# Performance work log

Hardware: AMD Instinct MI355X
Metric: run time of the kernel (lower is better)

## Reference

```python
"""Hybrid post-norm (DeepNorm) decoder trunk: DEPTH layers, each a single parallel-branch mixer sub-layer.

Inputs:  x (BATCH, SEQ, D_MODEL) float32 residual stream, mem (BATCH, 256, D_MODEL) float32 memory tokens,
         positions (BATCH, SEQ) int32 absolute positions (used by the partial rotary only),
         plus per-layer parameters stacked on a leading DEPTH axis.
Output:  (BATCH, SEQ, D_MODEL).

Per layer: one combined input projection -> four branches [S5 diagonal SSM | DSA top-k sparse attention |
Mamba-2 SSD | memory cross-attention], each multiplied by its own SiLU gate path, projected to D_MODEL,
merged by per-channel sigmoid gates, one output projection, then x <- LayerNorm(alpha * x + out).
"""
import math
import jax, jax.numpy as jnp
from jax import lax
import numpy as np

D_MODEL = 2048
BATCH = 2
SEQ = 16384
DEPTH = 2

S5_WIDTH = D_MODEL // 4
S5_GROUP = 16
S5_GROUPS = S5_WIDTH // S5_GROUP
S5_STATE = 64
HEAD_DIM = 64
ATTN_HEADS = 8
ATTN_KV_HEADS = 2
ATTN_WIDTH = ATTN_HEADS * HEAD_DIM
IDX_HEADS = 4
IDX_DIM = 64
TOPK_MAX = 256
Q_BLOCK = 128
SSD_WIDTH = D_MODEL // 2
SSD_HEAD_DIM = 64
SSD_HEADS = SSD_WIDTH // SSD_HEAD_DIM
SSD_GROUPS = 2
SSD_STATE = 128
SSD_CONV = 4
SSD_CHUNK = 128
SSD_XBC = SSD_WIDTH + 2 * SSD_GROUPS * SSD_STATE
MEM_LEN = 256
MEM_HEADS = 4
MEM_WIDTH = MEM_HEADS * HEAD_DIM
N_BRANCH = 4
ROPE_THETA = 500000.0
ROPE_DIM = HEAD_DIM // 4
DEEPNORM_ALPHA = (2 * DEPTH) ** 0.25
DEEPNORM_BETA = (8 * DEPTH) ** -0.25
LN_EPS = 1e-5
RMS_EPS = 1e-5

SPLITS = (
    ('s5_u', S5_WIDTH), ('s5_z', S5_WIDTH),
    ('att_q', ATTN_WIDTH), ('att_k', ATTN_KV_HEADS * HEAD_DIM), ('att_v', ATTN_KV_HEADS * HEAD_DIM), ('att_z', ATTN_WIDTH),
    ('idx_q', IDX_HEADS * IDX_DIM), ('idx_k', IDX_DIM), ('idx_w', IDX_HEADS),
    ('ssd_z', SSD_WIDTH), ('ssd_xbc', SSD_XBC), ('ssd_dt', SSD_HEADS),
    ('mem_q', MEM_WIDTH), ('mem_z', MEM_WIDTH),
    ('gates', N_BRANCH * D_MODEL),
)
IN_WIDTH = sum(w for _, w in SPLITS)


def split_columns(h):
    offs = np.cumsum([w for _, w in SPLITS])[:-1].tolist()
    return dict(zip([n for n, _ in SPLITS], jnp.split(h, offs, axis=-1)))


def layer_norm(x, g, b):
    xf = x.astype(jnp.float32)
    mu = jnp.mean(xf, -1, keepdims=True)
    var = jnp.mean(jnp.square(xf - mu), -1, keepdims=True)
    return ((xf - mu) * lax.rsqrt(var + LN_EPS) * g + b).astype(x.dtype)


def partial_rope(x, pos):
    half = ROPE_DIM // 2
    inv = ROPE_THETA ** (-jnp.arange(half, dtype=jnp.float32) * 2.0 / ROPE_DIM)
    ang = pos.astype(jnp.float32)[:, :, None, None] * inv
    cos, sin = jnp.cos(ang), jnp.sin(ang)
    xr = x[..., :ROPE_DIM].astype(jnp.float32)
    x1, x2 = xr[..., :half], xr[..., half:]
    rot = jnp.concatenate([x1 * cos - x2 * sin, x2 * cos + x1 * sin], -1).astype(x.dtype)
    return jnp.concatenate([rot, x[..., ROPE_DIM:]], -1)


def _complex_affine_combine(e1, e2):
    a1r, a1i, b1r, b1i = e1
    a2r, a2i, b2r, b2i = e2
    ar = a2r * a1r - a2i * a1i
    ai = a2r * a1i + a2i * a1r
    br = a2r * b1r - a2i * b1i + b2r
    bi = a2r * b1i + a2i * b1r + b2i
    return (ar, ai, br, bi)


def s5_mixer(u, lam_re, lam_im, log_dt, b_re, b_im, c_re, c_im, d_skip, w_glu, b_glu):
    bsz, L, _ = u.shape
    f32 = jnp.float32
    uf = u.reshape(bsz, L, S5_GROUPS, S5_GROUP).astype(f32)
    dt = jnp.exp(log_dt.astype(f32))[:, None]
    lr, li = lam_re.astype(f32), lam_im.astype(f32)
    mag = jnp.exp(lr * dt)
    ar, ai = mag * jnp.cos(li * dt), mag * jnp.sin(li * dt)
    den = lr * lr + li * li
    nr, ni = ar - 1.0, ai
    fr, fi = (nr * lr + ni * li) / den, (ni * lr - nr * li) / den
    bbr = fr[..., None] * b_re - fi[..., None] * b_im
    bbi = fr[..., None] * b_im + fi[..., None] * b_re
    bu_r = jnp.einsum('blgh,gph->blgp', uf, bbr.astype(f32))
    bu_i = jnp.einsum('blgh,gph->blgp', uf, bbi.astype(f32))
    a_r = jnp.broadcast_to(ar, bu_r.shape)
    a_i = jnp.broadcast_to(ai, bu_r.shape)
    _, _, s_r, s_i = lax.associative_scan(_complex_affine_combine, (a_r, a_i, bu_r, bu_i), axis=1)
    y = (jnp.einsum('blgp,ghp->blgh', s_r, c_re.astype(f32))
         - jnp.einsum('blgp,ghp->blgh', s_i, c_im.astype(f32))
         + d_skip.astype(f32) * uf)
    y = jax.nn.gelu(y.reshape(bsz, L, S5_WIDTH))
    y = y * jax.nn.sigmoid(y @ w_glu.astype(f32) + b_glu.astype(f32))
    return y.astype(u.dtype)


def dsa_attention(q, k, v, qi, ki, wi):
    bsz, L = q.shape[:2]
    f32 = jnp.float32
    topk = min(TOPK_MAX, L // 4)
    nb = L // Q_BLOCK
    grp = ATTN_HEADS // ATTN_KV_HEADS
    key_pos = jnp.arange(L)
    kif = ki.astype(f32)

    def blockify(t):
        return jnp.moveaxis(t.reshape((bsz, nb, Q_BLOCK) + t.shape[2:]), 1, 0)

    def block(args):
        qb, qib, wib, start = args
        qpos = start + jnp.arange(Q_BLOCK)
        visible = key_pos[None, :] <= qpos[:, None]
        s = jax.nn.relu(jnp.einsum('bqhd,bsd->bqhs', qib.astype(f32), kif))
        score = jnp.einsum('bqhs,bqh->bqs', s, wib.astype(f32))
        score = jnp.where(visible[None], score, -jnp.inf)
        _, sel = lax.top_k(score, topk)
        valid = sel <= qpos[None, :, None]
        kg = jax.vmap(lambda kk, ii: kk[ii])(k, sel)
        vg = jax.vmap(lambda vv, ii: vv[ii])(v, sel)
        qg = qb.reshape(bsz, Q_BLOCK, ATTN_KV_HEADS, grp, HEAD_DIM)
        logits = jnp.einsum('bqgjd,bqkgd->bqgjk', qg, kg).astype(f32) * (HEAD_DIM ** -0.5)
        logits = jnp.where(valid[:, :, None, None, :], logits, -jnp.inf)
        p = jax.nn.softmax(logits, axis=-1).astype(vg.dtype)
        o = jnp.einsum('bqgjk,bqkgd->bqgjd', p, vg)
        return o.reshape(bsz, Q_BLOCK, ATTN_WIDTH)

    starts = jnp.arange(nb) * Q_BLOCK
    out = lax.map(block, (blockify(q), blockify(qi), blockify(wi), starts))
    return jnp.moveaxis(out, 0, 1).reshape(bsz, L, ATTN_WIDTH)


def causal_depthwise_conv(x, w, b):
    y = lax.conv_general_dilated(x, w[:, None, :].astype(x.dtype), window_strides=(1,),
                                 padding=[(SSD_CONV - 1, 0)], dimension_numbers=('NWC', 'WIO', 'NWC'),
                                 feature_group_count=x.shape[-1])
    return y + b


def ssd_mixer(z, xbc, dt_raw, conv_w, conv_b, dt_bias, a_log, d_skip, norm_g):
    bsz, L, _ = xbc.shape
    f32 = jnp.float32
    hpg = SSD_HEADS // SSD_GROUPS
    nc = L // SSD_CHUNK
    xbc = jax.nn.silu(causal_depthwise_conv(xbc, conv_w, conv_b))
    xs, bm, cm = jnp.split(xbc, [SSD_WIDTH, SSD_WIDTH + SSD_GROUPS * SSD_STATE], axis=-1)
    x5 = xs.reshape(bsz, nc, SSD_CHUNK, SSD_GROUPS, hpg, SSD_HEAD_DIM).astype(f32)
    bm = bm.reshape(bsz, nc, SSD_CHUNK, SSD_GROUPS, SSD_STATE).astype(f32)
    cm = cm.reshape(bsz, nc, SSD_CHUNK, SSD_GROUPS, SSD_STATE).astype(f32)
    dt = jax.nn.softplus(dt_raw.astype(f32) + dt_bias.astype(f32))
    dt = dt.reshape(bsz, nc, SSD_CHUNK, SSD_GROUPS, hpg)
    a = -jnp.exp(a_log.astype(f32)).reshape(SSD_GROUPS, hpg)
    acs = jnp.cumsum(jnp.moveaxis(dt * a, 2, -1), axis=-1)
    xdt = x5 * dt[..., None]
    idx = jnp.arange(SSD_CHUNK)
    causal = idx[:, None] >= idx[None, :]
    seg = acs[..., :, None] - acs[..., None, :]
    lmat = jnp.exp(jnp.where(causal, seg, -jnp.inf))
    cb = jnp.einsum('bclgn,bcsgn->bcgls', cm, bm)
    y_diag = jnp.einsum('bcgls,bcgjls,bcsgjp->bclgjp', cb, lmat, xdt)
    decay_states = jnp.exp(acs[..., -1:] - acs)
    states = jnp.einsum('bclgn,bcgjl,bclgjp->bcgjpn', bm, decay_states, xdt)
    chunk_decay = jnp.exp(acs[..., -1])

    def step(h, inp):
        st, dec = inp
        return h * dec[..., None, None] + st, h

    h0 = jnp.zeros_like(states[:, 0])
    _, prev = lax.scan(step, h0, (jnp.moveaxis(states, 1, 0), jnp.moveaxis(chunk_decay, 1, 0)))
    prev = jnp.moveaxis(prev, 0, 1)
    y_off = jnp.einsum('bclgn,bcgjpn,bcgjl->bclgjp', cm, prev, jnp.exp(acs))
    y = y_diag + y_off + x5 * d_skip.astype(f32).reshape(SSD_GROUPS, hpg)[..., None]
    y = y.reshape(bsz, L, SSD_WIDTH) * jax.nn.silu(z.astype(f32))
    yg = y.reshape(bsz, L, SSD_GROUPS, SSD_WIDTH // SSD_GROUPS)
    yg = yg * lax.rsqrt(jnp.mean(yg * yg, -1, keepdims=True) + RMS_EPS)
    return (yg.reshape(bsz, L, SSD_WIDTH) * norm_g.astype(f32)).astype(z.dtype)


def memory_attention(q, k, v):
    logits = jnp.einsum('blhd,bmhd->bhlm', q, k).astype(jnp.float32) * (HEAD_DIM ** -0.5)
    p = jax.nn.softmax(logits, axis=-1).astype(v.dtype)
    return jnp.einsum('bhlm,bmhd->blhd', p, v)


def nrm(k, shape, scale):
    return jax.random.normal(k, shape, jnp.float32) * scale


def setup_inputs(seed: int = 0) -> dict:
    key = jax.random.key(seed)
    ks = list(jax.random.split(key, 32))
    nd = DEPTH
    G, P, H = S5_GROUPS, S5_STATE, S5_GROUP
    x = nrm(ks[0], (BATCH, SEQ, D_MODEL), 1.0)
    mem = nrm(ks[1], (BATCH, MEM_LEN, D_MODEL), 1.0)
    positions = (jax.random.randint(ks[2], (BATCH, 1), 0, 4096) + jnp.arange(SEQ)[None, :]).astype(jnp.int32)
    w_in = nrm(ks[3], (nd, D_MODEL, IN_WIDTH), D_MODEL ** -0.5)
    b_gate = nrm(ks[4], (nd, N_BRANCH * D_MODEL), 0.02)
    s5_lam_re = -0.5 + nrm(ks[5], (nd, G, P), 0.01)
    s5_lam_im = math.pi * jnp.arange(P, dtype=jnp.float32) + nrm(ks[6], (nd, G, P), 0.01)
    s5_log_dt = jax.random.uniform(ks[7], (nd, G), jnp.float32, math.log(1e-3), math.log(1e-1))
    s5_b_re = nrm(ks[8], (nd, G, P, H), (2 * H) ** -0.5)
    s5_b_im = nrm(ks[9], (nd, G, P, H), (2 * H) ** -0.5)
    s5_c_re = nrm(ks[10], (nd, G, H, P), (2 * P) ** -0.5)
    s5_c_im = nrm(ks[11], (nd, G, H, P), (2 * P) ** -0.5)
    s5_d = nrm(ks[12], (nd, G, H), 1.0)
    s5_w_glu = nrm(ks[13], (nd, S5_WIDTH, S5_WIDTH), S5_WIDTH ** -0.5)
    s5_b_glu = nrm(ks[14], (nd, S5_WIDTH), 0.02)
    ssd_conv_w = nrm(ks[15], (nd, SSD_CONV, SSD_XBC), SSD_CONV ** -0.5)
    ssd_conv_b = nrm(ks[16], (nd, SSD_XBC), 0.02)
    dt0 = jnp.exp(jax.random.uniform(ks[17], (nd, SSD_HEADS), jnp.float32, math.log(1e-3), math.log(1e-1)))
    ssd_dt_bias = dt0 + jnp.log(-jnp.expm1(-dt0))
    ssd_a_log = jnp.log(jax.random.uniform(ks[18], (nd, SSD_HEADS), jnp.float32, 1.0, 16.0))
    ssd_d = 1.0 + nrm(ks[19], (nd, SSD_HEADS), 0.1)
    ssd_norm_g = 1.0 + nrm(ks[20], (nd, SSD_WIDTH), 0.02)
    mem_w_kv = nrm(ks[21], (nd, D_MODEL, 2 * MEM_WIDTH), D_MODEL ** -0.5)
    w_br_s5 = nrm(ks[22], (nd, S5_WIDTH, D_MODEL), S5_WIDTH ** -0.5)
    w_br_attn = nrm(ks[23], (nd, ATTN_WIDTH, D_MODEL), ATTN_WIDTH ** -0.5)
    w_br_ssd = nrm(ks[24], (nd, SSD_WIDTH, D_MODEL), SSD_WIDTH ** -0.5)
    w_br_mem = nrm(ks[25], (nd, MEM_WIDTH, D_MODEL), MEM_WIDTH ** -0.5)
    w_out = nrm(ks[26], (nd, D_MODEL, D_MODEL), DEEPNORM_BETA * D_MODEL ** -0.5)
    ln_g = 1.0 + nrm(ks[27], (nd, D_MODEL), 0.02)
    ln_b = nrm(ks[28], (nd, D_MODEL), 0.02)
    return {"x": x, "mem": mem, "positions": positions, "w_in": w_in, "b_gate": b_gate,
            "s5_lam_re": s5_lam_re, "s5_lam_im": s5_lam_im, "s5_log_dt": s5_log_dt,
            "s5_b_re": s5_b_re, "s5_b_im": s5_b_im, "s5_c_re": s5_c_re, "s5_c_im": s5_c_im,
            "s5_d": s5_d, "s5_w_glu": s5_w_glu, "s5_b_glu": s5_b_glu,
            "ssd_conv_w": ssd_conv_w, "ssd_conv_b": ssd_conv_b, "ssd_dt_bias": ssd_dt_bias,
            "ssd_a_log": ssd_a_log, "ssd_d": ssd_d, "ssd_norm_g": ssd_norm_g,
            "mem_w_kv": mem_w_kv, "w_br_s5": w_br_s5, "w_br_attn": w_br_attn,
            "w_br_ssd": w_br_ssd, "w_br_mem": w_br_mem, "w_out": w_out,
            "ln_g": ln_g, "ln_b": ln_b}


def reference(x, mem, positions, w_in, b_gate, s5_lam_re, s5_lam_im, s5_log_dt, s5_b_re, s5_b_im,
              s5_c_re, s5_c_im, s5_d, s5_w_glu, s5_b_glu, ssd_conv_w, ssd_conv_b, ssd_dt_bias,
              ssd_a_log, ssd_d, ssd_norm_g, mem_w_kv, w_br_s5, w_br_attn, w_br_ssd, w_br_mem,
              w_out, ln_g, ln_b):
    bsz, L, _ = x.shape
    idx_scale = (IDX_HEADS ** -0.5) * (IDX_DIM ** -0.5)
    for i in range(DEPTH):
        p = split_columns(x @ w_in[i])
        y_s5 = s5_mixer(p['s5_u'], s5_lam_re[i], s5_lam_im[i], s5_log_dt[i], s5_b_re[i], s5_b_im[i],
                        s5_c_re[i], s5_c_im[i], s5_d[i], s5_w_glu[i], s5_b_glu[i])
        y_s5 = y_s5 * jax.nn.silu(p['s5_z'])
        q = partial_rope(p['att_q'].reshape(bsz, L, ATTN_HEADS, HEAD_DIM), positions)
        k = partial_rope(p['att_k'].reshape(bsz, L, ATTN_KV_HEADS, HEAD_DIM), positions)
        v = p['att_v'].reshape(bsz, L, ATTN_KV_HEADS, HEAD_DIM)
        qi = partial_rope(p['idx_q'].reshape(bsz, L, IDX_HEADS, IDX_DIM), positions)
        ki = partial_rope(p['idx_k'].reshape(bsz, L, 1, IDX_DIM), positions)[:, :, 0]
        wi = p['idx_w'] * idx_scale
        y_att = dsa_attention(q, k, v, qi, ki, wi) * jax.nn.silu(p['att_z'])
        y_ssd = ssd_mixer(p['ssd_z'], p['ssd_xbc'], p['ssd_dt'], ssd_conv_w[i], ssd_conv_b[i],
                          ssd_dt_bias[i], ssd_a_log[i], ssd_d[i], ssd_norm_g[i])
        mk, mv = jnp.split(mem @ mem_w_kv[i], 2, axis=-1)
        y_mem = memory_attention(p['mem_q'].reshape(bsz, L, MEM_HEADS, HEAD_DIM),
                                 mk.reshape(bsz, MEM_LEN, MEM_HEADS, HEAD_DIM),
                                 mv.reshape(bsz, MEM_LEN, MEM_HEADS, HEAD_DIM)).reshape(bsz, L, MEM_WIDTH)
        y_mem = y_mem * jax.nn.silu(p['mem_z'])
        g = jax.nn.sigmoid(p['gates'] + b_gate[i]).reshape(bsz, L, N_BRANCH, D_MODEL)
        merged = (g[:, :, 0] * (y_s5 @ w_br_s5[i]) + g[:, :, 1] * (y_att @ w_br_attn[i])
                  + g[:, :, 2] * (y_ssd @ w_br_ssd[i]) + g[:, :, 3] * (y_mem @ w_br_mem[i]))
        out = merged @ w_out[i]
        x = layer_norm(DEEPNORM_ALPHA * x + out, ln_g[i], ln_b[i])
    return x
```

## Files before the change

kernel.hip:

```cpp
#include <hip/hip_runtime.h>
#include <hip/hip_cooperative_groups.h>
#include <cstdio>
#include <cmath>
namespace cg = cooperative_groups;

#ifndef MK_COOP
#define MK_COOP 1
#endif
#ifndef PROBE_MASK
#define PROBE_MASK 0
#endif

typedef unsigned short bf;
typedef short bf16x8 __attribute__((ext_vector_type(8)));
typedef float f32x16 __attribute__((ext_vector_type(16)));
typedef float f32x4 __attribute__((ext_vector_type(4)));

#define TT 32768
#define LSEQ 16384
#define DM 2048
#define INW 13908
#define PW 5760
#define C_S5U 0
#define C_S5Z 512
#define C_ATQ 1024
#define C_ATK 1536
#define C_ATV 1664
#define C_ATZ 1792
#define C_IDQ 2304
#define C_IDK 2560
#define C_IDW 2624
#define C_SSZ 2640
#define C_XBC 3664
#define C_SDT 5200
#define C_MEQ 5216
#define C_MEZ 5472
#define YW 2304
#define Y_S5 0
#define Y_ATT 512
#define Y_SSD 1024
#define Y_MEM 2048
#define CAP 512
#define HALF_LDS 73728

struct Params {
  const float *x, *mem; const int* pos;
  const float *w_in, *b_gate, *lam_re, *lam_im, *log_dt, *b_re, *b_im, *c_re, *c_im, *s5_d, *w_glu, *b_glu,
      *conv_w, *conv_b, *dt_bias, *a_log, *ssd_d, *norm_g, *mem_w_kv, *w_br_s5, *w_br_attn, *w_br_ssd, *w_br_mem,
      *w_out, *ln_g, *ln_b;
  float* out;
  bf *WinT, *WbrT, *WoutT, *WgluT, *WmemT, *memb, *xb, *P, *Y, *YG, *KIF, *MK, *MVT, *CM, *KVC, *GS;
  float *ST, *CS, *END, *CD, *SB, *SA;
  float inv[8];
};

__device__ __forceinline__ float ozero() { float z = 0.f; asm volatile("" : "+v"(z)); return z; }
__device__ __forceinline__ int otid_full() { int t = threadIdx.x; asm volatile("" : "+v"(t)); return t; }
__device__ __forceinline__ int otid() { return otid_full() & 255; }
#define HB (__builtin_amdgcn_readfirstlane(otid_full() >> 8))
#define VB ((int)blockIdx.x * 2 + HB)
#define G2 ((int)gridDim.x * 2)
__device__ __forceinline__ float bf2f(bf v) { return __uint_as_float(((unsigned)v) << 16); }
__device__ __forceinline__ float bflo(unsigned u) { return __uint_as_float(u << 16); }
__device__ __forceinline__ float bfhi(unsigned u) { return __uint_as_float(u & 0xFFFF0000u); }
__device__ __forceinline__ unsigned pk2(float lo, float hi) {
  unsigned r; asm("v_cvt_pk_bf16_f32 %0, %1, %2" : "=v"(r) : "v"(lo), "v"(hi)); return r;
}
__device__ __forceinline__ bf f2bf(float f) { return (bf)(pk2(f, 0.f) & 0xFFFFu); }
__device__ __forceinline__ float sigmoidf_(float x) { return 1.f / (1.f + __expf(-x)); }
__device__ __forceinline__ float siluf_(float x) { return x / (1.f + __expf(-x)); }
__device__ __forceinline__ float geluf_(float x) {
  float u = 0.7978845608028654f * (x + 0.044715f * x * x * x);
  float t = 1.f - 2.f / (1.f + __expf(2.f * u));
  return 0.5f * x * (1.f + t);
}
__device__ __forceinline__ f32x16 mfma32(bf16x8 a, bf16x8 b, f32x16 c) { return __builtin_amdgcn_mfma_f32_32x32x16_bf16(a, b, c, 0, 0, 0); }
__device__ __forceinline__ f32x4 mfma16(bf16x8 a, bf16x8 b, f32x4 c) { return __builtin_amdgcn_mfma_f32_16x16x32_bf16(a, b, c, 0, 0, 0); }

__device__ __forceinline__ bool tile_map(int L, int nMt, int nNt, int SM, int SN, int& tm, int& tn) {
  int per = SM * SN; int x = L & 7; int jj = L >> 3; int sl = jj / per; int j = jj - sl * per; int S = sl * 8 + x;
  int nSn = nNt / SN; int NS = (nMt / SM) * nSn;
  if (S >= NS) return false;
  int mg = S / nSn, ng = S - mg * nSn;
  tm = mg * SM + j / SN; tn = ng * SN + j % SN; return true;
}

typedef unsigned u32x4 __attribute__((ext_vector_type(4)));
struct GStage { u32x4 a0, a1, b0, b1; };
#define G_LOAD(S, ko) { S.a0 = *(const u32x4*)(ga + (ko)); S.a1 = *(const u32x4*)(ga + a64 + (ko)); S.b0 = *(const u32x4*)(gb + (ko)); S.b1 = *(const u32x4*)(gb + b64 + (ko)); }
#define G_WRITE(S, base) { *(u32x4*)(sA + (base) + woff) = S.a0; *(u32x4*)(sA + (base) + woff + 5120) = S.a1; *(u32x4*)(sB + (base) + woff) = S.b0; *(u32x4*)(sB + (base) + woff + 5120) = S.b1; }
#define G_ITER(kt, cur, S)                                                          \
  {                                                                                 \
    _Pragma("unroll") for (int ks = 0; ks < 2; ks++) {                              \
      bf16x8 a0 = *(const bf16x8*)(sA + (cur) + aoff + ks * 32);                    \
      bf16x8 a1 = *(const bf16x8*)(sA + (cur) + aoff + 2560 + ks * 32);             \
      bf16x8 b0 = *(const bf16x8*)(sB + (cur) + boff + ks * 32);                    \
      bf16x8 b1 = *(const bf16x8*)(sB + (cur) + boff + 2560 + ks * 32);             \
      acc[0][0] = mfma32(b0, a0, acc[0][0]);                                        \
      acc[0][1] = mfma32(b1, a0, acc[0][1]);                                        \
      acc[1][0] = mfma32(b0, a1, acc[1][0]);                                        \
      acc[1][1] = mfma32(b1, a1, acc[1][1]);                                        \
    }                                                                               \
    if ((kt) + 1 < nk) {                                                            \
      G_WRITE(S, 10240 - (cur))                                                     \
      if ((kt) + 1 + D < nk) G_LOAD(S, ((kt) + 1 + D) * 32)                         \
    }                                                                               \
    __syncthreads();                                                                \
  }
template <int D>
__device__ __forceinline__ void gemm_acc(const bf* __restrict__ A, int lda, const bf* __restrict__ Bt, int ldb, int K,
                                         f32x16 (&acc)[2][2], char* sm) {
  const int tid = otid(), lane = tid & 63, w = tid >> 6, wr = w >> 1, wc = w & 1, r32 = lane & 31, h5 = lane >> 5;
  const int lrow = tid >> 2, lch = tid & 3;
  const bf* ga = A + (size_t)lrow * lda + lch * 8;
  const bf* gb = Bt + (size_t)lrow * ldb + lch * 8;
  const size_t a64 = (size_t)64 * lda, b64 = (size_t)64 * ldb;
  const int nk = K >> 5;
  char* sA = sm; char* sB = sm + 20480;
  const int woff = lrow * 80 + lch * 16;
  const int aoff = (wr * 64 + r32) * 80 + h5 * 16, boff = (wc * 64 + r32) * 80 + h5 * 16;
  GStage S0, S1, S2, S3;
  G_LOAD(S0, 0) G_LOAD(S1, 32)
  if (D == 4) { G_LOAD(S2, 64) G_LOAD(S3, 96) }
  G_WRITE(S0, 0)
  if (D < nk) G_LOAD(S0, D * 32)
  __syncthreads();
  for (int kt0 = 0; kt0 < nk; kt0 += D) {
    if (D == 4) {
      G_ITER(kt0, 0, S1) G_ITER(kt0 + 1, 10240, S2) G_ITER(kt0 + 2, 0, S3) G_ITER(kt0 + 3, 10240, S0)
    } else {
      G_ITER(kt0, 0, S1) G_ITER(kt0 + 1, 10240, S0)
    }
  }
}
#define ZERO_ACC(a) { const float z_ = ozero(); for (int i_ = 0; i_ < 2; i_++) for (int j_ = 0; j_ < 2; j_++) for (int r_ = 0; r_ < 16; r_++) a[i_][j_][r_] = z_; }


extern __shared__ __attribute__((aligned(16))) char dynsm[];
#define G8_HT (128 * 64)
#define G8_SA(b, h) ((bf*)dynsm + ((b) * 2 + (h)) * G8_HT)
#define G8_SB(b, h) ((bf*)dynsm + (4 + (b) * 2 + (h)) * G8_HT)
__device__ __forceinline__ int g8_lds_byte(int r, int c) {
  int st = (r >> 4) * 2 + (c >> 5), rr = r & 15, cc = c & 31, ob = rr * 64 + cc * 2;
  return st * 1024 + (ob ^ (((ob >> 9) & 1) << 5));
}
__device__ __forceinline__ void g8_stage_rc(int b, int& R, int& C) {
  int st = b / 1024, sb = b % 1024, swz = sb ^ (((sb >> 9) & 1) << 5);
  R = (st >> 1) * 16 + swz / 64; C = (st & 1) * 32 + (swz % 64) / 2;
}
#define G8_LAS __attribute__((address_space(3)))
#define G8_HTB (128 * 64 * 2)
#define G8_OSA(b, h) (((b) * 2 + (h)) * G8_HTB)
#define G8_OSB(b, h) ((4 + (b) * 2 + (h)) * G8_HTB)
#define G8_STAGE(bufoff, gbase, voff) do { _Pragma("unroll") for (int _i = 0; _i < 2; ++_i) \
    __builtin_amdgcn_global_load_lds((const unsigned*)((const char*)(gbase) + (voff)[_i]), (G8_LAS unsigned*)(lds + (bufoff) + ldsw + _i * 8192), 16, 0, 0); } while (0)
#define G8_LDA(dst, b, h) do { _Pragma("unroll") for (int m = 0; m < 4; ++m) _Pragma("unroll") for (int k = 0; k < 2; ++k) dst[m][k] = *(const G8_LAS bf16x8*)(lds + G8_OSA(b, h) + aoff + m * 2048 + k * 1024); } while (0)
#define G8_LDB(dst, b, h) do { _Pragma("unroll") for (int n = 0; n < 2; ++n) _Pragma("unroll") for (int k = 0; k < 2; ++k) dst[n][k] = *(const G8_LAS bf16x8*)(lds + G8_OSB(b, h) + boff + n * 2048 + k * 1024); } while (0)
#define G8_MMA(ai, bj, At_, Bt_) do { __builtin_amdgcn_s_setprio(1);                                                 \
    _Pragma("unroll") for (int m = 0; m < 4; ++m) _Pragma("unroll") for (int n = 0; n < 2; ++n) _Pragma("unroll") for (int k = 0; k < 2; ++k) \
      acc[ai][bj][m][n] = __builtin_amdgcn_mfma_f32_16x16x32_bf16(Bt_[n][k], At_[m][k], acc[ai][bj][m][n], 0, 0, 0); \
    __builtin_amdgcn_s_setprio(0); } while (0)
#define G8_WAIT_V(n) asm volatile("s_waitcnt vmcnt(" #n ")" ::: "memory")
#define G8_WAIT_L(n) asm volatile("s_waitcnt lgkmcnt(" #n ")" ::: "memory")
#define G8_BAR __builtin_amdgcn_s_barrier()
#define G8_SCHED __builtin_amdgcn_sched_barrier(0)

__device__ __forceinline__ void gemm256(const bf* __restrict__ A, int lda, const bf* __restrict__ Bt, int ldb, int K,
                                        int brow, int bcol, f32x4 (&acc)[2][2][4][2]) {
  G8_LAS unsigned char* lds = (G8_LAS unsigned char*)dynsm;
  const int tid = otid_full(), wid = __builtin_amdgcn_readfirstlane(tid >> 6), lane = tid & 63, wr = wid >> 2, wc = wid & 3, fr = lane & 15, fq = lane >> 4;
  unsigned voffA[2], voffB[2];
#pragma unroll
  for (int i = 0; i < 2; ++i) { int R, C; g8_stage_rc(tid * 16 + i * 8192, R, C); voffA[i] = (unsigned)(R * lda + C) * 2u; voffB[i] = (unsigned)(R * ldb + C) * 2u; }
  const size_t kstep = 128;
  const size_t hstepA = (size_t)128 * lda * 2, hstepB = (size_t)128 * ldb * 2;
  const unsigned ldsw = (unsigned)wid * 1024u;
  const int aoff = g8_lds_byte(wr * 64 + fr, fq * 8), boff = g8_lds_byte(wc * 32 + fr, fq * 8);
  const char* cA = (const char*)A + (size_t)brow * lda * 2; const char* cB = (const char*)Bt + (size_t)bcol * ldb * 2;
  bf16x8 At[4][2], B0[2][2], B1[2][2];
  const int nt = K / 64;
  __syncthreads();
  G8_STAGE(G8_OSB(0, 0), cB, voffB); G8_STAGE(G8_OSA(0, 0), cA, voffA); G8_STAGE(G8_OSB(0, 1), cB + hstepB, voffB); G8_STAGE(G8_OSA(0, 1), cA + hstepA, voffA);
  if (wr == 1) G8_BAR;
  G8_WAIT_V(4); G8_BAR;
  G8_STAGE(G8_OSB(1, 0), cB + kstep, voffB); G8_STAGE(G8_OSA(1, 0), cA + kstep, voffA); G8_STAGE(G8_OSB(1, 1), cB + hstepB + kstep, voffB);
  G8_WAIT_V(6); G8_BAR;
  for (int t = 0; t < nt - 2; t += 2) {
    const char* a1 = cA + (size_t)(t + 1) * kstep;
    const char* a2 = cA + (size_t)(t + 2) * kstep; const char* b2 = cB + (size_t)(t + 2) * kstep;
    const char* a3 = a2 + kstep; const char* b3 = b2 + kstep;
    G8_LDB(B0, 0, 0); G8_SCHED; G8_LDA(At, 0, 0); G8_STAGE(G8_OSA(1, 1), a1 + hstepA, voffA);
    G8_WAIT_L(8); G8_BAR; G8_WAIT_L(0); G8_MMA(0, 0, At, B0); G8_BAR; G8_SCHED;
    G8_LDB(B1, 0, 1); G8_STAGE(G8_OSB(0, 0), b2, voffB);
    G8_BAR; G8_WAIT_L(0); G8_MMA(0, 1, At, B1); G8_BAR;
    G8_LDA(At, 0, 1); G8_STAGE(G8_OSA(0, 0), a2, voffA);
    G8_BAR; G8_WAIT_L(0); G8_MMA(1, 0, At, B0); G8_BAR; G8_SCHED;
    G8_STAGE(G8_OSB(0, 1), b2 + hstepB, voffB);
    G8_WAIT_V(6); G8_BAR; G8_MMA(1, 1, At, B1); G8_BAR;
    G8_LDB(B0, 1, 0); G8_SCHED; G8_LDA(At, 1, 0); G8_STAGE(G8_OSA(0, 1), a2 + hstepA, voffA);
    G8_WAIT_L(8); G8_BAR; G8_WAIT_L(0); G8_MMA(0, 0, At, B0); G8_BAR; G8_SCHED;
    G8_LDB(B1, 1, 1); G8_STAGE(G8_OSB(1, 0), b3, voffB);
    G8_BAR; G8_WAIT_L(0); G8_MMA(0, 1, At, B1); G8_BAR;
    G8_LDA(At, 1, 1); G8_STAGE(G8_OSA(1, 0), a3, voffA);
    G8_BAR; G8_WAIT_L(0); G8_MMA(1, 0, At, B0); G8_BAR; G8_SCHED;
    G8_STAGE(G8_OSB(1, 1), b3 + hstepB, voffB);
    G8_WAIT_V(6); G8_BAR; G8_MMA(1, 1, At, B1); G8_BAR;
  }
  { const char* a1 = cA + (size_t)(nt - 1) * kstep;
    G8_LDB(B0, 0, 0); G8_LDA(At, 0, 0); G8_STAGE(G8_OSA(1, 1), a1 + hstepA, voffA);
    G8_BAR; G8_WAIT_L(0); G8_MMA(0, 0, At, B0); G8_BAR;
    G8_LDB(B1, 0, 1); G8_BAR; G8_WAIT_L(0); G8_MMA(0, 1, At, B1); G8_BAR;
    G8_LDA(At, 0, 1); G8_WAIT_V(4); G8_BAR; G8_WAIT_L(0); G8_MMA(1, 0, At, B0); G8_MMA(1, 1, At, B1); G8_BAR; }
  { G8_LDB(B0, 1, 0); G8_LDA(At, 1, 0); G8_WAIT_V(2); G8_BAR; G8_WAIT_L(0); G8_MMA(0, 0, At, B0); G8_BAR;
    G8_LDB(B1, 1, 1); G8_WAIT_V(0); G8_BAR; G8_WAIT_L(0); G8_MMA(0, 1, At, B1); G8_BAR;
    G8_LDA(At, 1, 1); G8_BAR; G8_WAIT_L(0); G8_MMA(1, 0, At, B0); G8_MMA(1, 1, At, B1); G8_BAR; }
  if (wr == 0) G8_BAR;
}
#define ZERO_ACC8(a) { float z_ = 0.f; asm volatile("" : "+v"(z_)); _Pragma("unroll") for (int i_ = 0; i_ < 2; i_++) _Pragma("unroll") for (int j_ = 0; j_ < 2; j_++) _Pragma("unroll") for (int m_ = 0; m_ < 4; m_++) _Pragma("unroll") for (int n_ = 0; n_ < 2; n_++) a[i_][j_][m_][n_] = (f32x4){z_, z_, z_, z_}; }
__device__ __forceinline__ bool tile_order(int L, int nM, int nN, int& pm, int& pn) {
  const int nwg = nM * nN; if (L >= nwg) return false;
  int wgid = L; { const int q = nwg / 8, r = nwg % 8, xcd = wgid % 8, off = wgid / 8; wgid = (xcd < r ? xcd * (q + 1) : r * (q + 1) + (xcd - r) * q) + off; }
  const int nig = 8 * nN, gid = wgid / nig, fm = gid * 8, gsz = (nM - fm) < 8 ? (nM - fm) : 8;
  pm = fm + ((wgid % nig) % gsz); pn = (wgid % nig) / gsz; return true;
}

__device__ __forceinline__ void transpose_tile(const float* __restrict__ src, int R, int C, bf* __restrict__ dst, int ldd, int off, int tile, bf* sm) {
  const int tilesC = (C + 63) >> 6;
  const int tr = tile / tilesC, tc = tile - tr * tilesC;
  const int r0 = tr * 64, c0 = tc * 64;
  const int tid = otid();
#pragma unroll
  for (int i = 0; i < 4; i++) {
    int r = (tid >> 4) + 16 * i; int c = (tid & 15) * 4;
    const float zt_ = ozero(); float4 v = make_float4(zt_, zt_, zt_, zt_);
    if (c0 + c < C) v = *(const float4*)(src + (size_t)(r0 + r) * C + c0 + c);
    sm[(c + 0) * 66 + r] = f2bf(v.x); sm[(c + 1) * 66 + r] = f2bf(v.y);
    sm[(c + 2) * 66 + r] = f2bf(v.z); sm[(c + 3) * 66 + r] = f2bf(v.w);
  }
  __syncthreads();
  {
    int c = tid >> 2, ch = (tid & 3) * 16;
    if (c0 + c < C) {
      unsigned wv[8];
#pragma unroll
      for (int k = 0; k < 8; k++) wv[k] = *(const unsigned*)(sm + c * 66 + ch + 2 * k);
      bf* d = dst + (size_t)(c0 + c) * ldd + off + r0 + ch;
      *(uint4*)d = make_uint4(wv[0], wv[1], wv[2], wv[3]);
      *(uint4*)(d + 8) = make_uint4(wv[4], wv[5], wv[6], wv[7]);
    }
  }
  __syncthreads();
}

__device__ __forceinline__ bool try_tr(int& t, const float* src, int R, int C, bf* dst, int ldd, int off, bf* sm) {
  int nt = (R >> 6) * ((C + 63) >> 6);
  if (t < nt) { transpose_tile(src, R, C, dst, ldd, off, t, sm); return true; }
  t -= nt; return false;
}

__device__ __forceinline__ void phase0(const Params& p, char* smc) {
  bf* sm = (bf*)(smc + HB * HALF_LDS);
  const int perLayer = 32 * 218 + 256 + 256 + 512 + 128 + 1024 + 64 + 256;
  for (int task = VB; task < 2 * perLayer; task += G2) {
    int layer = task / perLayer; int t = task - layer * perLayer;
    bf* WbrL = p.WbrT + (size_t)layer * 2048 * YW;
    if (try_tr(t, p.w_in + (size_t)layer * DM * INW, 2048, INW, p.WinT + (size_t)layer * INW * 2048, 2048, 0, sm)) continue;
    if (try_tr(t, p.w_br_s5 + (size_t)layer * 512 * 2048, 512, 2048, WbrL, YW, 0, sm)) continue;
    if (try_tr(t, p.w_br_attn + (size_t)layer * 512 * 2048, 512, 2048, WbrL, YW, 512, sm)) continue;
    if (try_tr(t, p.w_br_ssd + (size_t)layer * 1024 * 2048, 1024, 2048, WbrL, YW, 1024, sm)) continue;
    if (try_tr(t, p.w_br_mem + (size_t)layer * 256 * 2048, 256, 2048, WbrL, YW, 2048, sm)) continue;
    if (try_tr(t, p.w_out + (size_t)layer * 2048 * 2048, 2048, 2048, p.WoutT + (size_t)layer * 2048 * 2048, 2048, 0, sm)) continue;
    if (try_tr(t, p.w_glu + (size_t)layer * 512 * 512, 512, 512, p.WgluT + (size_t)layer * 512 * 512, 512, 0, sm)) continue;
    if (try_tr(t, p.mem_w_kv + (size_t)layer * 2048 * 512, 2048, 512, p.WmemT + (size_t)layer * 512 * 2048, 2048, 0, sm)) continue;
  }
  const size_t gtid = (size_t)blockIdx.x * 512 + otid_full(), gstr = (size_t)gridDim.x * 512;
  for (size_t i = gtid; i < (size_t)TT * DM / 8; i += gstr) {
    float4 a = *(const float4*)(p.x + i * 8), b = *(const float4*)(p.x + i * 8 + 4);
    *(uint4*)(p.xb + i * 8) = make_uint4(pk2(a.x, a.y), pk2(a.z, a.w), pk2(b.x, b.y), pk2(b.z, b.w));
  }
  for (size_t i = gtid; i < (size_t)512 * DM / 8; i += gstr) {
    float4 a = *(const float4*)(p.mem + i * 8), b = *(const float4*)(p.mem + i * 8 + 4);
    *(uint4*)(p.memb + i * 8) = make_uint4(pk2(a.x, a.y), pk2(a.z, a.w), pk2(b.x, b.y), pk2(b.z, b.w));
  }
  for (size_t i = gtid; i < (size_t)TT; i += gstr) {
    const float ps = (float)p.pos[i];
#pragma unroll
    for (int j = 0; j < 8; j++) {
      float ang = ps * p.inv[j];
      float s, c; sincosf(ang, &s, &c);
      p.CS[i * 16 + j] = c; p.CS[i * 16 + 8 + j] = s;
    }
  }
  for (size_t i = gtid; i < 2 * 32 * 64; i += gstr) {
    int pp = (int)(i & 63), g = (int)((i >> 6) & 31), layer = (int)(i >> 11);
    float dt = expf(p.log_dt[layer * 32 + g]);
    float lr = p.lam_re[i], li = p.lam_im[i];
    float mag = expf(lr * dt);
    float sn, cs; sincosf(li * dt, &sn, &cs);
    float ar = mag * cs, ai = mag * sn;
    float den = lr * lr + li * li;
    float nr = ar - 1.f, ni = ai;
    float fr = (nr * lr + ni * li) / den, fi = (ni * lr - nr * li) / den;
    float* sb = p.SB + i * 32;
    const float* bre = p.b_re + i * 16; const float* bim = p.b_im + i * 16;
    for (int h = 0; h < 16; h++) {
      float br = bre[h], bi = bim[h];
      sb[h] = fr * br - fi * bi; sb[16 + h] = fr * bi + fi * br;
    }
    float pr = ar, pi = ai;
    for (int k = 0; k < 7; k++) { float nr2 = pr * pr - pi * pi, ni2 = 2.f * pr * pi; pr = nr2; pi = ni2; }
    p.SA[i * 4 + 0] = ar; p.SA[i * 4 + 1] = ai; p.SA[i * 4 + 2] = pr; p.SA[i * 4 + 3] = pi;
    for (int h = 0; h < 16; h++) {
      size_t ci = ((size_t)(layer * 32 + g) * 16 + h);
      p.CM[ci * 128 + pp] = f2bf(p.c_re[ci * 64 + pp]);
      p.CM[ci * 128 + 64 + pp] = f2bf(-p.c_im[ci * 64 + pp]);
    }
  }
}

__device__ __forceinline__ void phaseA(const Params& p, int layer) {
  const int tidf = otid_full();
  const int wid = __builtin_amdgcn_readfirstlane(tidf >> 6), lane = tidf & 63, wr = wid >> 2, wc = wid & 3, fr = lane & 15, fq = lane >> 4;
  const bf* Wl = p.WinT + (size_t)layer * INW * 2048;
  const int nA = 128 * 23;
  const int total = nA + (layer == 0 ? 8 : 0);
  for (int L = blockIdx.x; L < total; L += gridDim.x) {
    f32x4 acc[2][2][4][2]; ZERO_ACC8(acc);
    if (L < nA) {
      int pm, pn; tile_order(L, 128, 23, pm, pn);
      const int brow = pm * 256, bcol = pn * 256;
      gemm256(p.xb, 2048, Wl, 2048, 2048, brow, bcol, acc);
#pragma unroll
      for (int ai = 0; ai < 2; ai++)
#pragma unroll
        for (int m = 0; m < 4; m++) {
          const int tok = brow + ai * 128 + wr * 64 + m * 16 + fr;
#pragma unroll
          for (int bj = 0; bj < 2; bj++)
#pragma unroll
            for (int n = 0; n < 2; n++) {
              const int cb = bcol + bj * 128 + wc * 32 + n * 16;
              f32x4 v = acc[ai][bj][m][n];
              if (n == 0 && (wc & 1) == 0 && ((cb >= C_ATQ && cb < C_ATV) || (cb >= C_IDQ && cb < C_IDW))) {
                f32x4 cs = *(const f32x4*)(p.CS + (size_t)tok * 16 + 4 * (fq & 1));
                f32x4 sn = *(const f32x4*)(p.CS + (size_t)tok * 16 + 8 + 4 * (fq & 1));
#pragma unroll
                for (int e = 0; e < 4; e++) {
                  float o = __shfl_xor(v[e], 32);
                  v[e] = (fq < 2) ? (v[e] * cs[e] - o * sn[e]) : (v[e] * cs[e] + o * sn[e]);
                }
              }
              const int nn = cb + fq * 4;
              if (nn < 5716) {
                const int dn = nn + (nn >= 2628 ? 12 : 0);
                uint2 pv = make_uint2(pk2(v[0], v[1]), pk2(v[2], v[3]));
                *(uint2*)(p.P + (size_t)tok * PW + dn) = pv;
                if (nn >= C_IDK && nn < C_IDW) {
                  const int d = nn - C_IDK; const int b = tok >> 14, li = tok & 16383;
                  size_t o = ((((size_t)(b * 512 + (li >> 5)) * 4 + (d >> 4)) * 64 + ((d >> 3) & 1) * 32 + (li & 31)) * 8) + (d & 7);
                  *(uint2*)(p.KIF + o) = pv;
                }
                if (nn >= C_ATK && nn < C_ATZ) *(uint2*)(p.KVC + (size_t)tok * 256 + (nn - C_ATK)) = pv;
              }
            }
        }
    } else {
      const int t8 = L - nA; const int ly = t8 >> 2, tm = (t8 >> 1) & 1, tn = t8 & 1;
      gemm256(p.memb, 2048, p.WmemT + (size_t)ly * 512 * 2048, 2048, 2048, tm * 256, tn * 256, acc);
#pragma unroll
      for (int ai = 0; ai < 2; ai++)
#pragma unroll
        for (int m = 0; m < 4; m++) {
          const int row = tm * 256 + ai * 128 + wr * 64 + m * 16 + fr; const int b = row >> 8, mm = row & 255;
#pragma unroll
          for (int bj = 0; bj < 2; bj++)
#pragma unroll
            for (int n = 0; n < 2; n++)
#pragma unroll
              for (int e = 0; e < 4; e++) {
                const int nn = tn * 256 + bj * 128 + wc * 32 + n * 16 + fq * 4 + e; const float v = acc[ai][bj][m][n][e];
                if (nn < 256) { int h = nn >> 6, d = nn & 63; p.MK[((((size_t)ly * 2 + b) * 4 + h) * 256 + mm) * 64 + d] = f2bf(v); }
                else { int h = (nn - 256) >> 6, d = nn & 63; p.MVT[((((size_t)ly * 2 + b) * 4 + h) * 64 + d) * 256 + mm] = f2bf(v); }
              }
        }
    }
  }
}

__device__ __forceinline__ float softplusf_(float x) { return x > 15.f ? x : log1pf(__expf(x)); }

__device__ __forceinline__ void ssd_dt_acs(const Params& p, int layer, size_t tok0, int gg, float* sAcs, float* sDt) {
  const int tid = otid(), lane = tid & 63, w = tid >> 6;
#pragma unroll
  for (int k = 0; k < 2; k++) {
    const int hh = 2 * w + k, hd = gg * 8 + hh;
    const float bias = p.dt_bias[layer * 16 + hd], a = -__expf(p.a_log[layer * 16 + hd]);
    const int l0 = 2 * lane;
    float d0 = softplusf_(bf2f(p.P[(tok0 + l0) * PW + C_SDT + hd]) + bias);
    float d1 = softplusf_(bf2f(p.P[(tok0 + l0 + 1) * PW + C_SDT + hd]) + bias);
    float s0 = d0 * a, s1 = s0 + d1 * a;
    float xs = s1;
#pragma unroll
    for (int off = 1; off < 64; off <<= 1) { float v = __shfl_up(xs, off); if (lane >= off) xs += v; }
    float ex = xs - s1;
    sAcs[l0 * 8 + hh] = ex + s0; sAcs[(l0 + 1) * 8 + hh] = ex + s1;
    sDt[l0 * 8 + hh] = d0; sDt[(l0 + 1) * 8 + hh] = d1;
  }
}

struct Conv2 { float w0[4], w1[4], b0, b1, h0[3], h1[3]; };
__device__ __forceinline__ void conv_init(const Params& p, int layer, size_t tokb, int l, int ch, Conv2& c) {
  const float* cw = p.conv_w + (size_t)layer * 4 * 1536 + ch;
#pragma unroll
  for (int k = 0; k < 4; k++) { c.w0[k] = cw[k * 1536]; c.w1[k] = cw[k * 1536 + 1]; }
  c.b0 = p.conv_b[layer * 1536 + ch]; c.b1 = p.conv_b[layer * 1536 + ch + 1];
#pragma unroll
  for (int k = 0; k < 3; k++) {
    int ll = l - 3 + k; unsigned u = 0;
    if (ll >= 0) u = *(const unsigned*)(p.P + (tokb + ll) * PW + C_XBC + ch);
    c.h0[k] = bflo(u); c.h1[k] = bfhi(u);
  }
}
__device__ __forceinline__ void conv_step(const Params& p, size_t tokb, int l, int ch, Conv2& c, float& o0, float& o1) {
  unsigned u = *(const unsigned*)(p.P + (tokb + l) * PW + C_XBC + ch);
  float x0 = bflo(u), x1 = bfhi(u);
  float a0 = c.b0 + c.w0[0] * c.h0[0] + c.w0[1] * c.h0[1] + c.w0[2] * c.h0[2] + c.w0[3] * x0;
  float a1 = c.b1 + c.w1[0] * c.h1[0] + c.w1[1] * c.h1[1] + c.w1[2] * c.h1[2] + c.w1[3] * x1;
  c.h0[0] = c.h0[1]; c.h0[1] = c.h0[2]; c.h0[2] = x0;
  c.h1[0] = c.h1[1]; c.h1[1] = c.h1[2]; c.h1[2] = x1;
  o0 = siluf_(a0); o1 = siluf_(a1);
}

__device__ __forceinline__ void ssd_pass1(const Params& p, int layer, int task, char* sm) {
  const int tid = otid(), lane = tid & 63, w = tid >> 6, r32 = lane & 31, h5 = lane >> 5;
  const int gg = task & 1, c = (task >> 1) & 127, b = task >> 8;
  const size_t tokb = (size_t)b * LSEQ; const int lc0 = c * 128; const size_t tok0 = tokb + lc0;
  float* sAcs = (float*)sm; float* sDt = (float*)(sm + 4096);
  bf* sBT = (bf*)(sm + 8192); bf* sXT = (bf*)(sm + 43008);
  __syncthreads();
  ssd_dt_acs(p, layer, tok0, gg, sAcs, sDt);
  {
    const int cp = tid & 63, tg = tid >> 6; const int ch = 1024 + gg * 128 + 2 * cp;
    Conv2 cv; conv_init(p, layer, tokb, lc0 + tg * 32, ch, cv);
    for (int l = tg * 32; l < tg * 32 + 32; l += 2) {
      float a0, a1, b0, b1;
      conv_step(p, tokb, lc0 + l, ch, cv, a0, a1);
      conv_step(p, tokb, lc0 + l + 1, ch, cv, b0, b1);
      *(unsigned*)(sBT + (2 * cp) * 136 + l) = pk2(a0, b0);
      *(unsigned*)(sBT + (2 * cp + 1) * 136 + l) = pk2(a1, b1);
    }
  }
  __syncthreads();
  if (tid < 8) p.CD[((size_t)(b * 128 + c)) * 16 + gg * 8 + tid] = __expf(sAcs[127 * 8 + tid]);
  for (int hh = 0; hh < 8; hh++) {
    const int hd = gg * 8 + hh;
    if (hh) __syncthreads();
    {
      const int cp = tid & 31, tg = tid >> 5; const int ch = gg * 512 + hh * 64 + 2 * cp;
      const float aend = sAcs[127 * 8 + hh];
      Conv2 cv; conv_init(p, layer, tokb, lc0 + tg * 16, ch, cv);
      for (int l = tg * 16; l < tg * 16 + 16; l += 2) {
        float a0, a1, b0, b1;
        conv_step(p, tokb, lc0 + l, ch, cv, a0, a1);
        conv_step(p, tokb, lc0 + l + 1, ch, cv, b0, b1);
        float sa = sDt[l * 8 + hh] * __expf(aend - sAcs[l * 8 + hh]);
        float sb = sDt[(l + 1) * 8 + hh] * __expf(aend - sAcs[(l + 1) * 8 + hh]);
        *(unsigned*)(sXT + (2 * cp) * 136 + l) = pk2(a0 * sa, b0 * sb);
        *(unsigned*)(sXT + (2 * cp + 1) * 136 + l) = pk2(a1 * sa, b1 * sb);
      }
    }
    __syncthreads();
    f32x16 acc[2];
#pragma unroll
    for (int r = 0; r < 16; r++) { const float z_ = ozero(); acc[0][r] = z_; acc[1][r] = z_; }
#pragma unroll
    for (int ks = 0; ks < 8; ks++) {
      bf16x8 bfr = *(const bf16x8*)(sBT + (32 * w + r32) * 136 + ks * 16 + 8 * h5);
      bf16x8 x0 = *(const bf16x8*)(sXT + (r32) * 136 + ks * 16 + 8 * h5);
      bf16x8 x1 = *(const bf16x8*)(sXT + (32 + r32) * 136 + ks * 16 + 8 * h5);
      acc[0] = mfma32(x0, bfr, acc[0]);
      acc[1] = mfma32(x1, bfr, acc[1]);
    }
    float* st = p.ST + ((size_t)(b * 128 + c) * 16 + hd) * 64 * 128;
#pragma unroll
    for (int pi = 0; pi < 2; pi++)
#pragma unroll
      for (int r = 0; r < 16; r++) {
        int pp = 32 * pi + 8 * (r >> 2) + 4 * h5 + (r & 3);
        st[pp * 128 + 32 * w + r32] = acc[pi][r];
      }
  }
}

__device__ __forceinline__ void ssd_statepass(const Params& p, int task) {
  const int idx = task * 256 + otid();
  const int b = idx >> 15, e4 = idx & 32767;
  const int hd = e4 >> 11;
  const float zc_ = ozero(); float4 carry = make_float4(zc_, zc_, zc_, zc_);
  float* base = p.ST + (size_t)b * 128 * 131072 + (size_t)e4 * 4;
  const float* cd = p.CD + (size_t)b * 128 * 16 + hd;
  for (int c0 = 0; c0 < 128; c0 += 4) {
    float4 v[4]; float d[4];
#pragma unroll
    for (int k = 0; k < 4; k++) { v[k] = *(const float4*)(base + (size_t)(c0 + k) * 131072); d[k] = cd[(c0 + k) * 16]; }
#pragma unroll
    for (int k = 0; k < 4; k++) {
      *(float4*)(base + (size_t)(c0 + k) * 131072) = carry;
      carry.x = carry.x * d[k] + v[k].x; carry.y = carry.y * d[k] + v[k].y;
      carry.z = carry.z * d[k] + v[k].z; carry.w = carry.w * d[k] + v[k].w;
    }
  }
}

__device__ __forceinline__ void ssd_pass2(const Params& p, int layer, int task, char* sm) {
  const int tid = otid(), lane = tid & 63, w = tid >> 6, r32 = lane & 31, h5 = lane >> 5;
  const int lh = task & 1, gg = (task >> 1) & 1, c = (task >> 2) & 127, b = task >> 9;
  const size_t tokb = (size_t)b * LSEQ; const int lc0 = c * 128; const size_t tok0 = tokb + lc0;
  float* sAcs = (float*)sm; float* sDt = (float*)(sm + 4096);
  bf* sC = (bf*)(sm + 8192); bf* sB = (bf*)(sm + 25600); bf* sM = (bf*)(sm + 25600); bf* sXT = (bf*)(sm + 43008);
  float* sSsq = (float*)(sm + 60416);
  const int wr = w >> 1, wc = w & 1;
  const int nS = 64 * (lh + 1);
  __syncthreads();
  ssd_dt_acs(p, layer, tok0, gg, sAcs, sDt);
  if (tid < 64) sSsq[tid] = 0.f;
  {
    const int cp = tid & 63, tg = tid >> 6;
    {
      const int ch = 1280 + gg * 128 + 2 * cp;
      const int lst = 64 * lh + tg * 16;
      Conv2 cv; conv_init(p, layer, tokb, lc0 + lst, ch, cv);
      for (int l = lst; l < lst + 16; l++) {
        float a0, a1; conv_step(p, tokb, lc0 + l, ch, cv, a0, a1);
        *(unsigned*)(sC + (l - 64 * lh) * 136 + 2 * cp) = pk2(a0, a1);
      }
    }
    {
      const int ch = 1024 + gg * 128 + 2 * cp;
      const int per = nS >> 2; const int lst = tg * per;
      Conv2 cv; conv_init(p, layer, tokb, lc0 + lst, ch, cv);
      for (int l = lst; l < lst + per; l++) {
        float a0, a1; conv_step(p, tokb, lc0 + l, ch, cv, a0, a1);
        *(unsigned*)(sB + l * 136 + 2 * cp) = pk2(a0, a1);
      }
    }
  }
  __syncthreads();
  f32x16 cb[2];
#pragma unroll
  for (int r = 0; r < 16; r++) { const float z_ = ozero(); cb[0][r] = z_; cb[1][r] = z_; }
  if (64 * wc < nS) {
#pragma unroll
    for (int ks = 0; ks < 8; ks++) {
      bf16x8 af = *(const bf16x8*)(sC + (32 * wr + r32) * 136 + ks * 16 + 8 * h5);
      bf16x8 b0 = *(const bf16x8*)(sB + (64 * wc + r32) * 136 + ks * 16 + 8 * h5);
      bf16x8 b1 = *(const bf16x8*)(sB + (64 * wc + 32 + r32) * 136 + ks * 16 + 8 * h5);
      cb[0] = mfma32(af, b0, cb[0]);
      cb[1] = mfma32(af, b1, cb[1]);
    }
  }
  __syncthreads();
  const int wc2 = w & 1;
  for (int hh = 0; hh < 8; hh++) {
    const int hd = gg * 8 + hh;
    if (hh) __syncthreads();
    {
      const float dsk = p.ssd_d[layer * 16 + hd];
#pragma unroll
      for (int j = 0; j < 2; j++) {
        const int s = 64 * wc + 32 * j + r32;
        if (s < nS) {
          const float as = sAcs[s * 8 + hh];
#pragma unroll
          for (int r = 0; r < 16; r++) {
            const int lp = 32 * wr + 8 * (r >> 2) + 4 * h5 + (r & 3); const int l = 64 * lh + lp;
            float v = 0.f;
            if (s <= l) v = cb[j][r] * __expf(sAcs[l * 8 + hh] - as);
            if (s == l) v += dsk / sDt[l * 8 + hh];
            sM[lp * 136 + s] = f2bf(v);
          }
        }
      }
    }
    {
      const int cp = tid & 31, tg = tid >> 5; const int ch = gg * 512 + hh * 64 + 2 * cp;
      const int per = nS >> 3; const int lst = tg * per;
      Conv2 cv; conv_init(p, layer, tokb, lc0 + lst, ch, cv);
      for (int l = lst; l < lst + per; l += 2) {
        float a0, a1, b0, b1;
        conv_step(p, tokb, lc0 + l, ch, cv, a0, a1);
        conv_step(p, tokb, lc0 + l + 1, ch, cv, b0, b1);
        float sa = sDt[l * 8 + hh], sb = sDt[(l + 1) * 8 + hh];
        *(unsigned*)(sXT + (2 * cp) * 136 + l) = pk2(a0 * sa, b0 * sb);
        *(unsigned*)(sXT + (2 * cp + 1) * 136 + l) = pk2(a1 * sa, b1 * sb);
      }
    }
    __syncthreads();
    f32x16 yd, yo;
#pragma unroll
    for (int r = 0; r < 16; r++) { const float z_ = ozero(); yd[r] = z_; yo[r] = z_; }
    const int nks = nS >> 4;
    for (int ks = 0; ks < nks; ks++) {
      bf16x8 xf = *(const bf16x8*)(sXT + (32 * wc2 + r32) * 136 + ks * 16 + 8 * h5);
      bf16x8 mf = *(const bf16x8*)(sM + (32 * wr + r32) * 136 + ks * 16 + 8 * h5);
      yd = mfma32(xf, mf, yd);
    }
    {
      const float* pv = p.ST + (((size_t)(b * 128 + c) * 16 + hd) * 64 + 32 * wc2 + r32) * 128 + 8 * h5;
#pragma unroll
      for (int ks = 0; ks < 8; ks++) {
        float4 u0 = *(const float4*)(pv + ks * 16), u1 = *(const float4*)(pv + ks * 16 + 4);
        bf16x8 pf;
        unsigned q0 = pk2(u0.x, u0.y), q1 = pk2(u0.z, u0.w), q2 = pk2(u1.x, u1.y), q3 = pk2(u1.z, u1.w);
        pf[0] = (short)(q0 & 0xFFFF); pf[1] = (short)(q0 >> 16); pf[2] = (short)(q1 & 0xFFFF); pf[3] = (short)(q1 >> 16);
        pf[4] = (short)(q2 & 0xFFFF); pf[5] = (short)(q2 >> 16); pf[6] = (short)(q3 & 0xFFFF); pf[7] = (short)(q3 >> 16);
        bf16x8 cf = *(const bf16x8*)(sC + (32 * wr + r32) * 136 + ks * 16 + 8 * h5);
        yo = mfma32(pf, cf, yo);
      }
    }
    {
      const int lp = 32 * wr + r32; const int l = 64 * lh + lp; const size_t tok = tok0 + l;
      const float eo = __expf(sAcs[l * 8 + hh]);
      float ss = 0.f;
#pragma unroll
      for (int q = 0; q < 4; q++) {
        const int pp = 32 * wc2 + 8 * q + 4 * h5;
        uint2 zz = *(const uint2*)(p.P + tok * PW + C_SSZ + hd * 64 + pp);
        float v0 = (yd[4 * q] + eo * yo[4 * q]) * siluf_(bflo(zz.x));
        float v1 = (yd[4 * q + 1] + eo * yo[4 * q + 1]) * siluf_(bfhi(zz.x));
        float v2 = (yd[4 * q + 2] + eo * yo[4 * q + 2]) * siluf_(bflo(zz.y));
        float v3 = (yd[4 * q + 3] + eo * yo[4 * q + 3]) * siluf_(bfhi(zz.y));
        ss += v0 * v0 + v1 * v1 + v2 * v2 + v3 * v3;
        *(uint2*)(p.Y + tok * YW + Y_SSD + hd * 64 + pp) = make_uint2(pk2(v0, v1), pk2(v2, v3));
      }
      atomicAdd(&sSsq[lp], ss);
    }
  }
  __syncthreads();
  {
    const int lp = tid >> 2, part = tid & 3; const size_t tok = tok0 + 64 * lh + lp;
    const float rs = rsqrtf(sSsq[lp] * (1.f / 512.f) + 1e-5f);
    bf* yp = p.Y + tok * YW + Y_SSD + gg * 512 + part * 128;
    const float* ng = p.norm_g + layer * 1024 + gg * 512 + part * 128;
#pragma unroll 4
    for (int i = 0; i < 16; i++) {
      uint4 u = *(const uint4*)(yp + i * 8);
      float4 g0 = *(const float4*)(ng + i * 8), g1 = *(const float4*)(ng + i * 8 + 4);
      u.x = pk2(bflo(u.x) * rs * g0.x, bfhi(u.x) * rs * g0.y);
      u.y = pk2(bflo(u.y) * rs * g0.z, bfhi(u.y) * rs * g0.w);
      u.z = pk2(bflo(u.z) * rs * g1.x, bfhi(u.z) * rs * g1.y);
      u.w = pk2(bflo(u.w) * rs * g1.z, bfhi(u.w) * rs * g1.w);
      *(uint4*)(yp + i * 8) = u;
    }
  }
}

__device__ __forceinline__ void s5_load_u(const Params& p, size_t tok, int g, float* dst) {
  const uint4* src = (const uint4*)(p.P + tok * PW + C_S5U + g * 16);
  uint4 a = src[0], b = src[1];
  *(float4*)(dst + 0) = make_float4(bflo(a.x), bfhi(a.x), bflo(a.y), bfhi(a.y));
  *(float4*)(dst + 4) = make_float4(bflo(a.z), bfhi(a.z), bflo(a.w), bfhi(a.w));
  *(float4*)(dst + 8) = make_float4(bflo(b.x), bfhi(b.x), bflo(b.y), bfhi(b.y));
  *(float4*)(dst + 12) = make_float4(bflo(b.z), bfhi(b.z), bflo(b.w), bfhi(b.w));
}
#define S5_STEP(uu)                                                                     \
  {                                                                                     \
    float4 u0 = *(const float4*)((uu)), u1 = *(const float4*)((uu) + 4), u2 = *(const float4*)((uu) + 8), u3 = *(const float4*)((uu) + 12); \
    float br = Br[0] * u0.x, bi = Bi[0] * u0.x;                                         \
    br += Br[1] * u0.y; bi += Bi[1] * u0.y; br += Br[2] * u0.z; bi += Bi[2] * u0.z; br += Br[3] * u0.w; bi += Bi[3] * u0.w; \
    br += Br[4] * u1.x; bi += Bi[4] * u1.x; br += Br[5] * u1.y; bi += Bi[5] * u1.y; br += Br[6] * u1.z; bi += Bi[6] * u1.z; br += Br[7] * u1.w; bi += Bi[7] * u1.w; \
    br += Br[8] * u2.x; bi += Bi[8] * u2.x; br += Br[9] * u2.y; bi += Bi[9] * u2.y; br += Br[10] * u2.z; bi += Bi[10] * u2.z; br += Br[11] * u2.w; bi += Bi[11] * u2.w; \
    br += Br[12] * u3.x; bi += Bi[12] * u3.x; br += Br[13] * u3.y; bi += Bi[13] * u3.y; br += Br[14] * u3.z; bi += Bi[14] * u3.z; br += Br[15] * u3.w; bi += Bi[15] * u3.w; \
    float nr_ = ar * sr - ai * si + br; float ni_ = ar * si + ai * sr + bi; sr = nr_; si = ni_; \
  }

__device__ __forceinline__ void s5_pass1(const Params& p, int layer, int task, char* sm) {
  const int tid = otid(), lane = tid & 63, w = tid >> 6;
  const int gq = task & 7, c = (task >> 3) & 127, b = task >> 10;
  const int g = gq * 4 + w;
  const size_t tok0 = (size_t)b * LSEQ + c * 128;
  float* sU = (float*)(sm + w * 8192);
  __syncthreads();
  s5_load_u(p, tok0 + lane, g, sU + lane * 16);
  s5_load_u(p, tok0 + 64 + lane, g, sU + (64 + lane) * 16);
  const size_t pi = ((size_t)(layer * 32 + g)) * 64 + lane;
  float Br[16], Bi[16];
#pragma unroll
  for (int h = 0; h < 16; h++) { Br[h] = p.SB[pi * 32 + h]; Bi[h] = p.SB[pi * 32 + 16 + h]; }
  const float ar = p.SA[pi * 4], ai = p.SA[pi * 4 + 1];
  float sr = 0.f, si = 0.f;
  __builtin_amdgcn_wave_barrier();
  for (int l = 0; l < 128; l++) S5_STEP(sU + l * 16)
  *(float2*)(p.END + (((size_t)(b * 128 + c) * 32 + g) * 64 + lane) * 2) = make_float2(sr, si);
}

__device__ __forceinline__ void s5_carry(const Params& p, int layer, int task) {
  const int idx = task * 256 + otid();
  const int b = idx >> 11, gp = idx & 2047;
  const size_t pi = (size_t)layer * 2048 + gp;
  const float a128r = p.SA[pi * 4 + 2], a128i = p.SA[pi * 4 + 3];
  float sr = ozero(), si = ozero();
  float2* e = (float2*)p.END + (size_t)b * 128 * 2048 + gp;
  for (int c0 = 0; c0 < 128; c0 += 4) {
    float2 v[4];
#pragma unroll
    for (int k = 0; k < 4; k++) v[k] = e[(size_t)(c0 + k) * 2048];
#pragma unroll
    for (int k = 0; k < 4; k++) {
      e[(size_t)(c0 + k) * 2048] = make_float2(sr, si);
      float nr = a128r * sr - a128i * si + v[k].x, ni = a128r * si + a128i * sr + v[k].y; sr = nr; si = ni;
    }
  }
}

__device__ __forceinline__ void s5_pass2(const Params& p, int layer, int task, char* sm) {
  const int tid = otid(), lane = tid & 63, w = tid >> 6;
  const int c = task & 127, b = task >> 7;
  const size_t tok0 = (size_t)b * LSEQ + c * 128;
  float* sU = (float*)(sm + w * 10752); bf* sS = (bf*)(sm + w * 10752 + 2048);
  __syncthreads();
  for (int gi = 0; gi < 8; gi++) {
    const int g = w * 8 + gi;
    const size_t pi = ((size_t)(layer * 32 + g)) * 64 + lane;
    float Br[16], Bi[16];
#pragma unroll
    for (int h = 0; h < 16; h++) { Br[h] = p.SB[pi * 32 + h]; Bi[h] = p.SB[pi * 32 + 16 + h]; }
    const float ar = p.SA[pi * 4], ai = p.SA[pi * 4 + 1];
    float2 s0 = *(const float2*)(p.END + (((size_t)(b * 128 + c) * 32 + g) * 64 + lane) * 2);
    float sr = s0.x, si = s0.y;
    bf16x8 cf[4];
    {
      const bf* cm = p.CM + (((size_t)(layer * 32 + g)) * 16 + (lane & 15)) * 128 + 8 * (lane >> 4);
#pragma unroll
      for (int ks = 0; ks < 4; ks++) cf[ks] = *(const bf16x8*)(cm + ks * 32);
    }
    const float dsk = p.s5_d[(layer * 32 + g) * 16 + (lane & 15)];
    for (int sub = 0; sub < 4; sub++) {
      __builtin_amdgcn_wave_barrier();
      if (lane < 32) s5_load_u(p, tok0 + sub * 32 + lane, g, sU + lane * 16);
      __builtin_amdgcn_wave_barrier();
      for (int l = 0; l < 32; l++) {
        S5_STEP(sU + l * 16)
        sS[l * 136 + lane] = f2bf(sr); sS[l * 136 + 64 + lane] = f2bf(si);
      }
      __builtin_amdgcn_wave_barrier();
#pragma unroll
      for (int mb = 0; mb < 2; mb++) {
        const float z_ = ozero(); f32x4 acc = {z_, z_, z_, z_};
#pragma unroll
        for (int ks = 0; ks < 4; ks++) {
          bf16x8 af = *(const bf16x8*)(sS + (16 * mb + (lane & 15)) * 136 + ks * 32 + 8 * (lane >> 4));
          acc = mfma16(af, cf[ks], acc);
        }
#pragma unroll
        for (int r = 0; r < 4; r++) {
          const int l = 16 * mb + 4 * (lane >> 4) + r;
          float y = acc[r] + dsk * sU[l * 16 + (lane & 15)];
          p.YG[(tok0 + sub * 32 + l) * 512 + g * 16 + (lane & 15)] = f2bf(geluf_(y));
        }
      }
    }
  }
  __syncthreads();
  const int wr = w >> 1, wc = w & 1, r32 = lane & 31, h5 = lane >> 5;
  for (int tn = 0; tn < 4; tn++) {
    f32x16 acc[2][2]; ZERO_ACC(acc);
    gemm_acc<4>(p.YG + tok0 * 512, 512, p.WgluT + ((size_t)layer * 512 + tn * 128) * 512, 512, 512, acc, sm);
#pragma unroll
    for (int i = 0; i < 2; i++) {
      const size_t tok = tok0 + wr * 64 + i * 32 + r32;
#pragma unroll
      for (int j = 0; j < 2; j++)
#pragma unroll
        for (int q = 0; q < 4; q++) {
          const int n = tn * 128 + wc * 64 + j * 32 + q * 8 + h5 * 4;
          float4 bg = *(const float4*)(p.b_glu + layer * 512 + n);
          uint2 yy = *(const uint2*)(p.YG + tok * 512 + n);
          uint2 zz = *(const uint2*)(p.P + tok * PW + C_S5Z + n);
          float o0 = bflo(yy.x) * sigmoidf_(acc[i][j][4 * q] + bg.x) * siluf_(bflo(zz.x));
          float o1 = bfhi(yy.x) * sigmoidf_(acc[i][j][4 * q + 1] + bg.y) * siluf_(bfhi(zz.x));
          float o2 = bflo(yy.y) * sigmoidf_(acc[i][j][4 * q + 2] + bg.z) * siluf_(bflo(zz.y));
          float o3 = bfhi(yy.y) * sigmoidf_(acc[i][j][4 * q + 3] + bg.w) * siluf_(bfhi(zz.y));
          *(uint2*)(p.Y + tok * YW + Y_S5 + n) = make_uint2(pk2(o0, o1), pk2(o2, o3));
        }
    }
  }
}

__device__ __forceinline__ void mem_attn(const Params& p, int layer, int task) {
  const int tid = otid(), lane = tid & 63, h = tid >> 6;
  const int n16 = lane & 15, kq = lane >> 4;
  const size_t tok0 = (size_t)task * 16; const int b = (int)(tok0 >> 14);
  const bf* mk = p.MK + (((size_t)layer * 2 + b) * 4 + h) * 256 * 64;
  const bf* mvt = p.MVT + (((size_t)layer * 2 + b) * 4 + h) * 64 * 256;
  bf16x8 qf[2];
  {
    const bf* qp = p.P + (tok0 + n16) * PW + C_MEQ + h * 64 + 8 * kq;
    qf[0] = *(const bf16x8*)qp; qf[1] = *(const bf16x8*)(qp + 32);
  }
  f32x4 st[16];
#pragma unroll
  for (int kb = 0; kb < 16; kb++) {
    const bf* kp = mk + (size_t)(16 * kb + n16) * 64 + 8 * kq;
    bf16x8 a0 = *(const bf16x8*)kp, a1 = *(const bf16x8*)(kp + 32);
    const float z_ = ozero(); f32x4 acc = {z_, z_, z_, z_};
    acc = mfma16(a0, qf[0], acc); acc = mfma16(a1, qf[1], acc);
    st[kb] = acc * 0.125f;
  }
  float mx = -3.0e38f;
#pragma unroll
  for (int kb = 0; kb < 16; kb++)
#pragma unroll
    for (int r = 0; r < 4; r++) mx = fmaxf(mx, st[kb][r]);
  mx = fmaxf(mx, __shfl_xor(mx, 16)); mx = fmaxf(mx, __shfl_xor(mx, 32));
  float sum = 0.f;
#pragma unroll
  for (int kb = 0; kb < 16; kb++)
#pragma unroll
    for (int r = 0; r < 4; r++) { float e = __expf(st[kb][r] - mx); st[kb][r] = e; sum += e; }
  sum += __shfl_xor(sum, 16); sum += __shfl_xor(sum, 32);
  const float rinv = 1.f / sum;
  f32x4 o[4];
#pragma unroll
  for (int mb = 0; mb < 4; mb++) { const float z_ = ozero(); o[mb] = (f32x4){z_, z_, z_, z_}; }
#pragma unroll
  for (int k2 = 0; k2 < 8; k2++) {
    bf16x8 pf;
    unsigned q0 = pk2(st[2 * k2][0], st[2 * k2][1]), q1 = pk2(st[2 * k2][2], st[2 * k2][3]);
    unsigned q2 = pk2(st[2 * k2 + 1][0], st[2 * k2 + 1][1]), q3 = pk2(st[2 * k2 + 1][2], st[2 * k2 + 1][3]);
    pf[0] = (short)(q0 & 0xFFFF); pf[1] = (short)(q0 >> 16); pf[2] = (short)(q1 & 0xFFFF); pf[3] = (short)(q1 >> 16);
    pf[4] = (short)(q2 & 0xFFFF); pf[5] = (short)(q2 >> 16); pf[6] = (short)(q3 & 0xFFFF); pf[7] = (short)(q3 >> 16);
#pragma unroll
    for (int mb = 0; mb < 4; mb++) {
      const bf* vp = mvt + (size_t)(16 * mb + n16) * 256 + 32 * k2 + 4 * kq;
      uint2 v0 = *(const uint2*)vp, v1 = *(const uint2*)(vp + 16);
      bf16x8 af;
      af[0] = (short)(v0.x & 0xFFFF); af[1] = (short)(v0.x >> 16); af[2] = (short)(v0.y & 0xFFFF); af[3] = (short)(v0.y >> 16);
      af[4] = (short)(v1.x & 0xFFFF); af[5] = (short)(v1.x >> 16); af[6] = (short)(v1.y & 0xFFFF); af[7] = (short)(v1.y >> 16);
      o[mb] = mfma16(af, pf, o[mb]);
    }
  }
  const size_t tok = tok0 + n16;
#pragma unroll
  for (int mb = 0; mb < 4; mb++) {
    const int d = 16 * mb + 4 * kq;
    uint2 zz = *(const uint2*)(p.P + tok * PW + C_MEZ + h * 64 + d);
    float v0 = o[mb][0] * rinv * siluf_(bflo(zz.x)), v1 = o[mb][1] * rinv * siluf_(bfhi(zz.x));
    float v2 = o[mb][2] * rinv * siluf_(bflo(zz.y)), v3 = o[mb][3] * rinv * siluf_(bfhi(zz.y));
    *(uint2*)(p.Y + tok * YW + Y_MEM + h * 64 + d) = make_uint2(pk2(v0, v1), pk2(v2, v3));
  }
}

__device__ __forceinline__ void dsa_wave(const Params& p, int rank, char* sm) {
  const int tid = otid(), lane = tid & 63, w = tid >> 6, r32 = lane & 31, h5 = lane >> 5;
  const int b = rank & 1, qg = 2047 - (rank >> 1), l0 = qg * 8;
  const size_t tokb = (size_t)b * LSEQ;
  unsigned* cand = (unsigned*)(sm + w * (8 * CAP * 4));
  bf* Pb = (bf*)(sm + 65536 + w * 2048);
  bf16x8 aq[4];
  {
    const bf* qp = p.P + (tokb + l0 + (r32 >> 2)) * PW + C_IDQ + (r32 & 3) * 64 + 8 * h5;
#pragma unroll
    for (int ks = 0; ks < 4; ks++) aq[ks] = *(const bf16x8*)(qp + ks * 16);
  }
  float wv[4][4]; int ql[4];
#pragma unroll
  for (int g = 0; g < 4; g++) {
    ql[g] = l0 + 2 * g + h5;
    uint2 u = *(const uint2*)(p.P + (tokb + ql[g]) * PW + C_IDW);
    wv[g][0] = bflo(u.x) * 0.0625f; wv[g][1] = bfhi(u.x) * 0.0625f; wv[g][2] = bflo(u.y) * 0.0625f; wv[g][3] = bfhi(u.y) * 0.0625f;
  }
  unsigned Tg[4] = {0u, 0u, 0u, 0u}; float Tf[4];
  unsigned Tq = 0u; int cntv = 0;
  int nrep_ = (PROBE_MASK & 32) ? 2 : 1; asm volatile("" : "+s"(nrep_));
#pragma unroll 1
  for (int rep_ = 0; rep_ < nrep_; rep_++) {
  Tg[0] = Tg[1] = Tg[2] = Tg[3] = 0u; Tq = 0u; cntv = 0;
  Tf[0] = Tf[1] = Tf[2] = Tf[3] = -__builtin_inff();
  const int ntile = (l0 + 7) / 32 + 1;
  const bf* kif = p.KIF + (size_t)b * 512 * 2048 + lane * 8;
  bf16x8 bq[4][4];
#pragma unroll
  for (int s = 0; s < 4; s++)
    if (s < ntile) {
#pragma unroll
      for (int ks = 0; ks < 4; ks++) bq[s][ks] = *(const bf16x8*)(kif + (size_t)s * 2048 + ks * 512);
    }
  const unsigned ltmask = (1u << r32) - 1u;
  for (int tile0 = 0; tile0 < ntile; tile0 += 4) {
#pragma unroll
    for (int u = 0; u < 4; u++) {
      if ((u & 1) == 0) {
        unsigned long long over = __ballot(lane < 8 && cntv > CAP - 64);
        if (over) {
          while (over) {
            const int q = __builtin_ctzll(over); over &= over - 1;
            const int n = __builtin_amdgcn_readlane(cntv, q);
            unsigned* cb_ = cand + q * CAP;
            unsigned e[8];
#pragma unroll
            for (int i = 0; i < 8; i++) e[i] = (i * 64 + lane < n) ? cb_[i * 64 + lane] : 0u;
            unsigned T = 0u; int cT = n;
            for (int bit = 31; bit >= 14; bit--) {
              const unsigned cnd = T | (1u << bit); int cc = 0;
#pragma unroll
              for (int i = 0; i < 8; i++) cc += __popcll(__ballot(e[i] >= cnd));
              if (cc >= 256) { T = cnd; cT = cc; }
            }
            if (cT > 320) {
              for (int bit = 13; bit >= 0; bit--) {
                const unsigned cnd = T | (1u << bit); int cc = 0;
#pragma unroll
                for (int i = 0; i < 8; i++) cc += __popcll(__ballot(e[i] >= cnd));
                if (cc >= 256) T = cnd;
              }
            }
            int pos = 0;
#pragma unroll
            for (int i = 0; i < 8; i++) {
              const bool keep = e[i] >= T; const unsigned long long m = __ballot(keep);
              if (keep) cb_[pos + __popcll(m & ((1ull << lane) - 1ull))] = e[i];
              pos += __popcll(m);
            }
            if (lane == q) { cntv = pos; Tq = T; }
          }
#pragma unroll
          for (int g = 0; g < 4; g++) {
            unsigned tlo = __builtin_amdgcn_readlane(Tq, 2 * g), thi = __builtin_amdgcn_readlane(Tq, 2 * g + 1);
            Tg[g] = h5 ? thi : tlo;
            const unsigned sh = Tg[g] & 0xFFFFC000u;
            const unsigned fb = (sh & 0x80000000u) ? (sh ^ 0x80000000u) : ~sh;
            Tf[g] = Tg[g] ? __uint_as_float(fb) : -__builtin_inff();
          }
        }
      }
      const int tile = tile0 + u;
      if (tile >= ntile) break;
      f32x16 acc = {0.f, 0.f, 0.f, 0.f, 0.f, 0.f, 0.f, 0.f, 0.f, 0.f, 0.f, 0.f, 0.f, 0.f, 0.f, 0.f};
#pragma unroll
      for (int ks = 0; ks < 4; ks++) acc = mfma32(aq[ks], bq[u][ks], acc);
      if (tile + 4 < ntile) {
#pragma unroll
        for (int ks = 0; ks < 4; ks++) bq[u][ks] = *(const bf16x8*)(kif + (size_t)(tile + 4) * 2048 + ks * 512);
      }
      const int kidx = tile * 32 + r32;
      const bool diag = (tile * 32 + 31 > l0);
#pragma unroll
      for (int g = 0; g < 4; g++) {
        const float r0 = __int_as_float(max(__float_as_int(acc[4 * g]), 0)), r1 = __int_as_float(max(__float_as_int(acc[4 * g + 1]), 0));
        const float r2 = __int_as_float(max(__float_as_int(acc[4 * g + 2]), 0)), r3 = __int_as_float(max(__float_as_int(acc[4 * g + 3]), 0));
        float sc = r0 * wv[g][0]; sc = fmaf(r1, wv[g][1], sc); sc = fmaf(r2, wv[g][2], sc); sc = fmaf(r3, wv[g][3], sc);
        bool c = sc >= Tf[g];
        if (diag) c = c && (kidx <= ql[g]);
        if (__ballot(c)) {
          const float s2 = sc + 0.f;
          unsigned uu = __float_as_uint(s2); uu ^= ((unsigned)((int)uu >> 31) | 0x80000000u);
          const unsigned pk = (uu & 0xFFFFC000u) | (unsigned)(16383 - kidx);
          const bool pass = c && (pk >= Tg[g]);
          const unsigned long long m = __ballot(pass);
          if (m) {
            const unsigned lo = (unsigned)m, hi = (unsigned)(m >> 32);
            const int cA = __builtin_amdgcn_readlane(cntv, 2 * g), cB = __builtin_amdgcn_readlane(cntv, 2 * g + 1);
            if (pass) {
              const int base = h5 ? cB : cA; const unsigned mm = h5 ? hi : lo;
              cand[(2 * g + h5) * CAP + base + __popc(mm & ltmask)] = pk;
            }
            if (lane == 2 * g) cntv += __popc(lo);
            if (lane == 2 * g + 1) cntv += __popc(hi);
          }
        }
      }
    }
  }
  {
    unsigned long long over = __ballot(lane < 8 && cntv > 256);
    while (over) {
      const int q = __builtin_ctzll(over); over &= over - 1;
      const int n = __builtin_amdgcn_readlane(cntv, q);
      unsigned* cb_ = cand + q * CAP;
      unsigned e[8];
#pragma unroll
      for (int i = 0; i < 8; i++) e[i] = (i * 64 + lane < n) ? cb_[i * 64 + lane] : 0u;
      unsigned T = 0u;
      for (int bit = 31; bit >= 0; bit--) {
        const unsigned cnd = T | (1u << bit); int cc = 0;
#pragma unroll
        for (int i = 0; i < 8; i++) cc += __popcll(__ballot(e[i] >= cnd));
        if (cc >= 256) T = cnd;
      }
      int pos = 0;
#pragma unroll
      for (int i = 0; i < 8; i++) {
        const bool keep = e[i] >= T; const unsigned long long m = __ballot(keep);
        if (keep) cb_[pos + __popcll(m & ((1ull << lane) - 1ull))] = e[i];
        pos += __popcll(m);
      }
      if (lane == q) { cntv = pos; Tq = T; }
    }
  }
  }
  __builtin_amdgcn_wave_barrier();
  const int n16 = lane & 15, kq = lane >> 4;
  for (int q = 0; q < 8; q++) {
    const int n = __builtin_amdgcn_readlane(cntv, q);
    const unsigned* sel = cand + q * CAP;
    const size_t tq = tokb + l0 + q;
    for (int grp = 0; grp < 2; grp++) {
      bf16x8 qa0, qa1;
#pragma unroll
      for (int k = 0; k < 8; k++) { int zi_ = 0; asm volatile("" : "+v"(zi_)); qa0[k] = (short)zi_; qa1[k] = (short)zi_; }
      if (n16 < 4) {
        const bf* qp = p.P + tq * PW + C_ATQ + (grp * 4 + n16) * 64 + 8 * kq;
        qa0 = *(const bf16x8*)qp; qa1 = *(const bf16x8*)(qp + 32);
      }
      f32x4 lg[16];
#pragma unroll
      for (int t = 0; t < 16; t++) {
        const int slot = t * 16 + n16; const bool valid = slot < n;
        const int key = valid ? (16383 - (int)(sel[slot] & 0x3FFFu)) : 0;
        const bf* kp = p.KVC + (tokb + key) * 256 + grp * 64 + 8 * kq;
        bf16x8 b0 = *(const bf16x8*)kp, b1 = *(const bf16x8*)(kp + 32);
        const float zc_ = ozero(); f32x4 cc = {zc_, zc_, zc_, zc_};
        cc = mfma16(qa0, b0, cc); cc = mfma16(qa1, b1, cc);
        const bool ok = valid && (kq == 0);
#pragma unroll
        for (int r = 0; r < 4; r++) lg[t][r] = ok ? cc[r] * 0.125f : -3.0e38f;
      }
      float mx[4], sm4[4];
#pragma unroll
      for (int r = 0; r < 4; r++) {
        float m = lg[0][r];
#pragma unroll
        for (int t = 1; t < 16; t++) m = fmaxf(m, lg[t][r]);
#pragma unroll
        for (int off = 1; off < 64; off <<= 1) m = fmaxf(m, __shfl_xor(m, off));
        mx[r] = m;
      }
#pragma unroll
      for (int r = 0; r < 4; r++) {
        float s = 0.f;
#pragma unroll
        for (int t = 0; t < 16; t++) { float e = (lg[t][r] > -1.0e38f) ? __expf(lg[t][r] - mx[r]) : 0.f; lg[t][r] = e; s += e; }
#pragma unroll
        for (int off = 1; off < 64; off <<= 1) s += __shfl_xor(s, off);
        sm4[r] = s;
      }
      __builtin_amdgcn_wave_barrier();
      if (kq == 0) {
#pragma unroll
        for (int t = 0; t < 16; t++)
          *(uint2*)(Pb + (t * 16 + n16) * 4) = make_uint2(pk2(lg[t][0], lg[t][1]), pk2(lg[t][2], lg[t][3]));
      }
      __builtin_amdgcn_wave_barrier();
      float o[32];
#pragma unroll
      for (int i = 0; i < 32; i++) o[i] = ozero();
      const int ksg = lane >> 3, dc = lane & 7;
#pragma unroll 8
      for (int stp = 0; stp < 32; stp++) {
        const int slot = stp * 8 + ksg;
        const int key = (slot < n) ? (16383 - (int)(sel[slot] & 0x3FFFu)) : 0;
        uint2 pp = *(const uint2*)(Pb + slot * 4);
        uint4 vv = *(const uint4*)(p.KVC + (tokb + key) * 256 + 128 + grp * 64 + dc * 8);
        float ph[4] = {bflo(pp.x), bfhi(pp.x), bflo(pp.y), bfhi(pp.y)};
        float vf[8] = {bflo(vv.x), bfhi(vv.x), bflo(vv.y), bfhi(vv.y), bflo(vv.z), bfhi(vv.z), bflo(vv.w), bfhi(vv.w)};
#pragma unroll
        for (int hh = 0; hh < 4; hh++)
#pragma unroll
          for (int d = 0; d < 8; d++) o[hh * 8 + d] += ph[hh] * vf[d];
      }
      const bool b5 = (lane >> 5) & 1, b4 = (lane >> 4) & 1, b3 = (lane >> 3) & 1;
      float o16[16], o8[8], o4[4];
#pragma unroll
      for (int i = 0; i < 16; i++) { float lo = o[i], hi = o[16 + i]; float snd = b5 ? lo : hi; float kp = b5 ? hi : lo; o16[i] = kp + __shfl_xor(snd, 32); }
#pragma unroll
      for (int i = 0; i < 8; i++) { float lo = o16[i], hi = o16[8 + i]; float snd = b4 ? lo : hi; float kp = b4 ? hi : lo; o8[i] = kp + __shfl_xor(snd, 16); }
#pragma unroll
      for (int i = 0; i < 4; i++) { float lo = o8[i], hi = o8[4 + i]; float snd = b3 ? lo : hi; float kp = b3 ? hi : lo; o4[i] = kp + __shfl_xor(snd, 8); }
      const int hsel = (b5 ? 2 : 0) + (b4 ? 1 : 0);
      const float ssum = b5 ? (b4 ? sm4[3] : sm4[2]) : (b4 ? sm4[1] : sm4[0]);
      const float rinv = 1.f / ssum;
      const int col = (grp * 4 + hsel) * 64 + dc * 8 + (b3 ? 4 : 0);
      uint2 zz = *(const uint2*)(p.P + tq * PW + C_ATZ + col);
      float v0 = o4[0] * rinv * siluf_(bflo(zz.x)), v1 = o4[1] * rinv * siluf_(bfhi(zz.x));
      float v2 = o4[2] * rinv * siluf_(bflo(zz.y)), v3 = o4[3] * rinv * siluf_(bfhi(zz.y));
      *(uint2*)(p.Y + tq * YW + Y_ATT + col) = make_uint2(pk2(v0, v1), pk2(v2, v3));
    }
  }
}

__device__ __forceinline__ void phaseB(const Params& p, int layer, char* sm0) {
  const int total = 512 + 2048 + 2048;
  char* sm = sm0 + HB * HALF_LDS;
  for (int t = VB; t < total; t += G2) {
    if (t < 512) ssd_pass1(p, layer, t, sm);
    else if (t < 2560) s5_pass1(p, layer, t - 512, sm);
    else mem_attn(p, layer, t - 2560);
  }
}
__device__ __forceinline__ void phaseC(const Params& p, int layer, char* sm0, bool dsa_only) {
  const int G = G2;
  const int total = dsa_only ? 1024 : 1024 + 256 + 16;
  char* sm = sm0 + HB * HALF_LDS;
  int rr = 0;
  for (int i = VB; i < total; i += G, rr++) {
    if (i < 1024) {
      int pos = i - rr * G; int idx = i;
      if ((rr & 1) && (rr * G + G <= 1024)) idx = rr * G + (G - 1 - pos);
      __syncthreads();
      dsa_wave(p, idx * 4 + (otid() >> 6), sm);
    } else if (i < 1280) ssd_statepass(p, i - 1024);
    else s5_carry(p, layer, i - 1280);
  }
}
__device__ __forceinline__ void phaseD(const Params& p, int layer, char* sm0) {
  const int total = 256 + 1024;
  char* sm = sm0 + HB * HALF_LDS;
  for (int t = VB; t < total; t += G2) {
    if (t < 256) s5_pass2(p, layer, t, sm);
    else ssd_pass2(p, layer, t - 256, sm);
  }
}

__device__ __forceinline__ void phaseE(const Params& p, int layer) {
  const int tidf = otid_full();
  const int wid = __builtin_amdgcn_readfirstlane(tidf >> 6), lane = tidf & 63, wr = wid >> 2, wc = wid & 3, fr = lane & 15, fq = lane >> 4;
  const bf* Wl = p.WinT + (size_t)layer * INW * 2048;
  const bf* Wb = p.WbrT + (size_t)layer * 2048 * YW;
  bf* merged = p.P;
  char* gsb = (char*)p.GS + (size_t)blockIdx.x * 131072;
  const unsigned gs_lane0 = (unsigned)tidf * 16u, lane_c40 = (unsigned)fq * 16u, lane_m0 = (unsigned)(fr * 2048 + fq * 4) * 2u;
  for (int L = blockIdx.x; L < 1024; L += gridDim.x) {
    int pm, pn; tile_order(L, 128, 8, pm, pn);
    const int brow = pm * 256, bcol = pn * 256;
#pragma unroll 1
    for (int s = 0; s < 8; s++) {
      const int br = s >> 1; const bool isBr = (s & 1) != 0;
      const int koff = br == 0 ? 0 : (br == 1 ? 512 : (br == 2 ? 1024 : 2048));
      const int kb = br == 2 ? 1024 : (br == 3 ? 256 : 512);
      const bf* A_ = isBr ? p.Y + koff : p.xb; const int lda_ = isBr ? YW : 2048;
      const bf* B_ = isBr ? Wb + koff : Wl + (size_t)(5716 + br * 2048) * 2048; const int ldb_ = isBr ? YW : 2048;
      const int K_ = isBr ? kb : 2048;
      f32x4 acc[2][2][4][2]; ZERO_ACC8(acc);
      gemm256(A_, lda_, B_, ldb_, K_, brow, bcol, acc);
      unsigned gs_lane = gs_lane0, lane_c4 = lane_c40, lane_m = lane_m0;
      asm volatile("" : "+v"(gs_lane), "+v"(lane_c4), "+v"(lane_m));
      if (!isBr) {
        const char* bgb = (const char*)(p.b_gate + (size_t)layer * 8192 + br * 2048 + bcol + wc * 32);
#pragma unroll
        for (int ai = 0; ai < 2; ai++)
#pragma unroll
          for (int bj = 0; bj < 2; bj++)
#pragma unroll
            for (int m = 0; m < 4; m++) {
              unsigned q[4];
#pragma unroll
              for (int n = 0; n < 2; n++) {
                float4 bg = *(const float4*)(bgb + (bj * 128 + n * 16) * 4 + lane_c4);
                f32x4 v = acc[ai][bj][m][n];
                q[2 * n] = pk2(sigmoidf_(v[0] + bg.x), sigmoidf_(v[1] + bg.y));
                q[2 * n + 1] = pk2(sigmoidf_(v[2] + bg.z), sigmoidf_(v[3] + bg.w));
              }
              *(uint4*)(gsb + ((ai * 2 + bj) * 4 + m) * 8192 + gs_lane) = make_uint4(q[0], q[1], q[2], q[3]);
              __builtin_amdgcn_sched_barrier(0);
            }
      } else {
        char* mb = (char*)merged + ((size_t)(brow + wr * 64) * 2048 + bcol + wc * 32) * 2;
#pragma unroll
        for (int ai = 0; ai < 2; ai++)
#pragma unroll
          for (int bj = 0; bj < 2; bj++)
#pragma unroll
            for (int m = 0; m < 4; m++) {
              uint4 g = *(const uint4*)(gsb + ((ai * 2 + bj) * 4 + m) * 8192 + gs_lane);
              const unsigned gq[4] = {g.x, g.y, g.z, g.w};
#pragma unroll
              for (int n = 0; n < 2; n++) {
                f32x4 v = acc[ai][bj][m][n];
                float o0 = bflo(gq[2 * n]) * v[0], o1 = bfhi(gq[2 * n]) * v[1], o2 = bflo(gq[2 * n + 1]) * v[2], o3 = bfhi(gq[2 * n + 1]) * v[3];
                char* mp = mb + ((size_t)(ai * 128 + m * 16) * 2048 + bj * 128 + n * 16) * 2 + lane_m;
                if (br) { uint2 old = *(const uint2*)mp; o0 += bflo(old.x); o1 += bfhi(old.x); o2 += bflo(old.y); o3 += bfhi(old.y); }
                *(uint2*)mp = make_uint2(pk2(o0, o1), pk2(o2, o3));
              }
              __builtin_amdgcn_sched_barrier(0);
            }
      }
    }
  }
}

__device__ __forceinline__ void phaseF(const Params& p, int layer) {
  const int tidf = otid_full();
  const int wid = __builtin_amdgcn_readfirstlane(tidf >> 6), lane = tidf & 63, wr = wid >> 2, wc = wid & 3, fr = lane & 15, fq = lane >> 4;
  const bf* merged = p.P;
  const float* xres = layer == 0 ? p.x : p.out;
  for (int L = blockIdx.x; L < 1024; L += gridDim.x) {
    int pm, pn; tile_order(L, 128, 8, pm, pn);
    const int brow = pm * 256, bcol = pn * 256;
    f32x4 acc[2][2][4][2]; ZERO_ACC8(acc);
    gemm256(merged, 2048, p.WoutT + (size_t)layer * 2048 * 2048, 2048, 2048, brow, bcol, acc);
#pragma unroll
    for (int ai = 0; ai < 2; ai++)
#pragma unroll
      for (int m = 0; m < 4; m++) {
        const size_t tok = brow + ai * 128 + wr * 64 + m * 16 + fr;
#pragma unroll
        for (int bj = 0; bj < 2; bj++)
#pragma unroll
          for (int n = 0; n < 2; n++) {
            const int col = bcol + bj * 128 + wc * 32 + n * 16 + fq * 4;
            float4 xr = *(const float4*)(xres + tok * 2048 + col);
            f32x4 v = acc[ai][bj][m][n];
            float4 o;
            o.x = 1.41421356237f * xr.x + v[0]; o.y = 1.41421356237f * xr.y + v[1];
            o.z = 1.41421356237f * xr.z + v[2]; o.w = 1.41421356237f * xr.w + v[3];
            *(float4*)(p.out + tok * 2048 + col) = o;
          }
      }
  }
}

__device__ __forceinline__ void phaseG(const Params& p, int layer) {
  const int lane = otid() & 63, w = otid() >> 6;
  const float* g = p.ln_g + layer * 2048; const float* bb = p.ln_b + layer * 2048;
  for (int t = VB; t < TT / 4; t += G2) {
    const size_t row = (size_t)t * 4 + w;
    float* xp = p.out + row * 2048;
    float4 v[8]; float s = 0.f;
#pragma unroll
    for (int i = 0; i < 8; i++) { v[i] = *(const float4*)(xp + (i * 64 + lane) * 4); s += v[i].x + v[i].y + v[i].z + v[i].w; }
#pragma unroll
    for (int off = 1; off < 64; off <<= 1) s += __shfl_xor(s, off);
    const float mu = s * (1.f / 2048.f);
    float q = 0.f;
#pragma unroll
    for (int i = 0; i < 8; i++) {
      float a = v[i].x - mu, b = v[i].y - mu, c = v[i].z - mu, d = v[i].w - mu; q += a * a + b * b + c * c + d * d;
    }
#pragma unroll
    for (int off = 1; off < 64; off <<= 1) q += __shfl_xor(q, off);
    const float rs = rsqrtf(q * (1.f / 2048.f) + 1e-5f);
#pragma unroll
    for (int i = 0; i < 8; i++) {
      const int col = (i * 64 + lane) * 4;
      float4 gg = *(const float4*)(g + col), bv = *(const float4*)(bb + col);
      float4 o;
      o.x = (v[i].x - mu) * rs * gg.x + bv.x; o.y = (v[i].y - mu) * rs * gg.y + bv.y;
      o.z = (v[i].z - mu) * rs * gg.z + bv.z; o.w = (v[i].w - mu) * rs * gg.w + bv.w;
      *(float4*)(xp + col) = o;
      if (layer == 0) *(uint2*)(p.xb + row * 2048 + col) = make_uint2(pk2(o.x, o.y), pk2(o.z, o.w));
    }
  }
}

__global__ void __launch_bounds__(512, 2) mega_kernel(Params p) {
  char* sm = dynsm;
  cg::grid_group grid = cg::this_grid();
  phase0(p, sm); grid.sync();
#pragma unroll 1
  for (int layer = 0; layer < 2; layer++) {
    int nA = (PROBE_MASK & 1) ? 2 : 1, nB = (PROBE_MASK & 2) ? 2 : 1, nC = (PROBE_MASK & 4) ? 2 : 1, nD = (PROBE_MASK & 8) ? 2 : 1, nE = (PROBE_MASK & 16) ? 2 : 1;
    asm volatile("" : "+s"(nA), "+s"(nB), "+s"(nC), "+s"(nD), "+s"(nE));
#pragma unroll 1
    for (int r = 0; r < nA; r++) phaseA(p, layer);
    grid.sync();
#pragma unroll 1
    for (int r = 0; r < nB; r++) phaseB(p, layer, sm);
    grid.sync();
#pragma unroll 1
    for (int r = 0; r < nC; r++) phaseC(p, layer, sm, r + 1 < nC);
    grid.sync();
#pragma unroll 1
    for (int r = 0; r < nD; r++) phaseD(p, layer, sm);
    grid.sync();
#pragma unroll 1
    for (int r = 0; r < nE; r++) phaseE(p, layer);
    grid.sync();
    phaseF(p, layer); grid.sync();
    phaseG(p, layer);
    if (layer == 0) grid.sync();
  }
}

extern "C" void kernel_launch(void* const* d_in, const int* in_sizes, int n_in, void* d_out, int out_size, void* d_ws,
                              size_t ws_size, hipStream_t stream) {
  Params p{};
  p.x = (const float*)d_in[0]; p.mem = (const float*)d_in[1]; p.pos = (const int*)d_in[2];
  p.w_in = (const float*)d_in[3]; p.b_gate = (const float*)d_in[4]; p.lam_re = (const float*)d_in[5];
  p.lam_im = (const float*)d_in[6]; p.log_dt = (const float*)d_in[7]; p.b_re = (const float*)d_in[8];
  p.b_im = (const float*)d_in[9]; p.c_re = (const float*)d_in[10]; p.c_im = (const float*)d_in[11];
  p.s5_d = (const float*)d_in[12]; p.w_glu = (const float*)d_in[13]; p.b_glu = (const float*)d_in[14];
  p.conv_w = (const float*)d_in[15]; p.conv_b = (const float*)d_in[16]; p.dt_bias = (const float*)d_in[17];
  p.a_log = (const float*)d_in[18]; p.ssd_d = (const float*)d_in[19]; p.norm_g = (const float*)d_in[20];
  p.mem_w_kv = (const float*)d_in[21]; p.w_br_s5 = (const float*)d_in[22]; p.w_br_attn = (const float*)d_in[23];
  p.w_br_ssd = (const float*)d_in[24]; p.w_br_mem = (const float*)d_in[25]; p.w_out = (const float*)d_in[26];
  p.ln_g = (const float*)d_in[27]; p.ln_b = (const float*)d_in[28];
  p.out = (float*)d_out;
  char* ws = (char*)d_ws; size_t off = 0;
  auto carve = [&](size_t bytes) { char* r = ws + off; off += (bytes + 255) & ~(size_t)255; return r; };
  p.WinT = (bf*)carve((size_t)2 * INW * 2048 * 2);
  p.WbrT = (bf*)carve((size_t)2 * 2048 * YW * 2);
  p.WoutT = (bf*)carve((size_t)2 * 2048 * 2048 * 2);
  p.WgluT = (bf*)carve((size_t)2 * 512 * 512 * 2);
  p.WmemT = (bf*)carve((size_t)2 * 512 * 2048 * 2);
  p.memb = (bf*)carve((size_t)512 * 2048 * 2);
  p.xb = (bf*)carve((size_t)TT * 2048 * 2);
  p.P = (bf*)carve((size_t)TT * PW * 2);
  p.Y = (bf*)carve((size_t)TT * YW * 2);
  p.YG = (bf*)carve((size_t)TT * 512 * 2);
  p.KIF = (bf*)carve((size_t)TT * 64 * 2);
  p.MK = (bf*)carve((size_t)2 * 2 * 4 * 256 * 64 * 2);
  p.MVT = (bf*)carve((size_t)2 * 2 * 4 * 256 * 64 * 2);
  p.CM = (bf*)carve((size_t)2 * 32 * 16 * 128 * 2);
  p.ST = (float*)carve((size_t)2 * 128 * 131072 * 4);
  p.CS = (float*)carve((size_t)TT * 16 * 4);
  p.END = (float*)carve((size_t)2 * 128 * 32 * 64 * 2 * 4);
  p.CD = (float*)carve((size_t)2 * 128 * 16 * 4);
  p.SB = (float*)carve((size_t)2 * 32 * 64 * 32 * 4);
  p.SA = (float*)carve((size_t)2 * 32 * 64 * 4 * 4);
  p.KVC = (bf*)carve((size_t)TT * 256 * 2);
  p.GS = (bf*)carve((size_t)256 * 16 * 512 * 16);
  if (off > ws_size) { fprintf(stderr, "workspace too small: need %zu have %zu\n", off, ws_size); return; }
  for (int j = 0; j < 8; j++) p.inv[j] = (float)pow(500000.0, -(double)j / 8.0);
  const size_t kDynLds = 2 * HALF_LDS;
  static int grid_blocks = 0;
  if (!grid_blocks) {
    int dev = 0, cus = 0, per_cu = 0;
    (void)hipGetDevice(&dev);
    (void)hipDeviceGetAttribute(&cus, hipDeviceAttributeMultiprocessorCount, dev);
    (void)hipFuncSetAttribute((const void*)mega_kernel, hipFuncAttributeMaxDynamicSharedMemorySize, (int)kDynLds);
    (void)hipOccupancyMaxActiveBlocksPerMultiprocessor(&per_cu, mega_kernel, 512, kDynLds);
    if (per_cu > 1) per_cu = 1;
    grid_blocks = cus * per_cu;
    if (grid_blocks > 256) grid_blocks = 256;
    grid_blocks -= grid_blocks % 8;
  }
  void* args[] = {&p};
  hipError_t e = hipLaunchCooperativeKernel((void*)mega_kernel, dim3(grid_blocks), dim3(512), args, kDynLds, stream);
  if (e != hipSuccess) fprintf(stderr, "cooperative launch failed: %s (grid %d)\n", hipGetErrorString(e), grid_blocks);
}
```

Baseline: 10.99 ms.

## Preload conv inputs, restructure DSA scan/softmax, vectorize S5 step, rebalance phaseD

Several unrelated changes. Conv-row global loads in the SSD passes are batched into register arrays before the recurrence, and SSD pass2 state fragments are prefetched ahead of the MFMA loop. DSA top-k scanning is double-buffered across groups of 8 tiles with specialised diagonal and non-diagonal paths. DSA softmax reductions use DPP, and both head groups are fused into a single PV accumulation loop. The S5 B-projection uses packed f32x2 FMAs, CAP and the LDS split are adjusted, and phaseD gets a static task assignment when the grid gives 512 virtual blocks. This trades higher register pressure (64-float accumulators, preload arrays) for more memory-level parallelism and fewer shuffles.

```diff
diff --git a/kernel.hip b/kernel.hip
--- a/kernel.hip
+++ b/kernel.hip
@@ -40,8 +40,8 @@
 #define Y_ATT 512
 #define Y_SSD 1024
 #define Y_MEM 2048
-#define CAP 512
-#define HALF_LDS 73728
+#define CAP 480
+#define HALF_LDS 77824
 
 struct Params {
   const float *x, *mem; const int* pos;
@@ -431,6 +431,19 @@
   o0 = siluf_(a0); o1 = siluf_(a1);
 }
 
+__device__ __forceinline__ void conv_val(unsigned u, Conv2& c, float& o0, float& o1) {
+  float x0 = bflo(u), x1 = bfhi(u);
+  float a0 = c.b0 + c.w0[0] * c.h0[0] + c.w0[1] * c.h0[1] + c.w0[2] * c.h0[2] + c.w0[3] * x0;
+  float a1 = c.b1 + c.w1[0] * c.h1[0] + c.w1[1] * c.h1[1] + c.w1[2] * c.h1[2] + c.w1[3] * x1;
+  c.h0[0] = c.h0[1]; c.h0[1] = c.h0[2]; c.h0[2] = x0;
+  c.h1[0] = c.h1[1]; c.h1[1] = c.h1[2]; c.h1[2] = x1;
+  o0 = siluf_(a0); o1 = siluf_(a1);
+}
+#define CONV_PRELOAD(raw, N, lfirst, nrows, ch)                                                           \
+  unsigned raw[N];                                                                                        \
+  _Pragma("unroll") for (int k_ = 0; k_ < N; k_++)                                                        \
+    raw[k_] = (k_ < (nrows)) ? *(const unsigned*)(p.P + (tokb + (lfirst) + k_) * PW + C_XBC + (ch)) : 0u;
+
 __device__ __forceinline__ void ssd_pass1(const Params& p, int layer, int task, char* sm) {
   const int tid = otid(), lane = tid & 63, w = tid >> 6, r32 = lane & 31, h5 = lane >> 5;
   const int gg = task & 1, c = (task >> 1) & 127, b = task >> 8;
@@ -442,10 +455,13 @@
   {
     const int cp = tid & 63, tg = tid >> 6; const int ch = 1024 + gg * 128 + 2 * cp;
     Conv2 cv; conv_init(p, layer, tokb, lc0 + tg * 32, ch, cv);
-    for (int l = tg * 32; l < tg * 32 + 32; l += 2) {
+    CONV_PRELOAD(raw, 32, lc0 + tg * 32, 32, ch)
+#pragma unroll
+    for (int k = 0; k < 32; k += 2) {
+      const int l = tg * 32 + k;
       float a0, a1, b0, b1;
-      conv_step(p, tokb, lc0 + l, ch, cv, a0, a1);
-      conv_step(p, tokb, lc0 + l + 1, ch, cv, b0, b1);
+      conv_val(raw[k], cv, a0, a1);
+      conv_val(raw[k + 1], cv, b0, b1);
       *(unsigned*)(sBT + (2 * cp) * 136 + l) = pk2(a0, b0);
       *(unsigned*)(sBT + (2 * cp + 1) * 136 + l) = pk2(a1, b1);
     }
@@ -459,10 +475,13 @@
       const int cp = tid & 31, tg = tid >> 5; const int ch = gg * 512 + hh * 64 + 2 * cp;
       const float aend = sAcs[127 * 8 + hh];
       Conv2 cv; conv_init(p, layer, tokb, lc0 + tg * 16, ch, cv);
-      for (int l = tg * 16; l < tg * 16 + 16; l += 2) {
+      CONV_PRELOAD(raw, 16, lc0 + tg * 16, 16, ch)
+#pragma unroll
+      for (int k = 0; k < 16; k += 2) {
+        const int l = tg * 16 + k;
         float a0, a1, b0, b1;
-        conv_step(p, tokb, lc0 + l, ch, cv, a0, a1);
-        conv_step(p, tokb, lc0 + l + 1, ch, cv, b0, b1);
+        conv_val(raw[k], cv, a0, a1);
+        conv_val(raw[k + 1], cv, b0, b1);
         float sa = sDt[l * 8 + hh] * __expf(aend - sAcs[l * 8 + hh]);
         float sb = sDt[(l + 1) * 8 + hh] * __expf(aend - sAcs[(l + 1) * 8 + hh]);
         *(unsigned*)(sXT + (2 * cp) * 136 + l) = pk2(a0 * sa, b0 * sb);
@@ -530,8 +549,11 @@
       const int ch = 1280 + gg * 128 + 2 * cp;
       const int lst = 64 * lh + tg * 16;
       Conv2 cv; conv_init(p, layer, tokb, lc0 + lst, ch, cv);
-      for (int l = lst; l < lst + 16; l++) {
-        float a0, a1; conv_step(p, tokb, lc0 + l, ch, cv, a0, a1);
+      CONV_PRELOAD(raw, 16, lc0 + lst, 16, ch)
+#pragma unroll
+      for (int k = 0; k < 16; k++) {
+        const int l = lst + k;
+        float a0, a1; conv_val(raw[k], cv, a0, a1);
         *(unsigned*)(sC + (l - 64 * lh) * 136 + 2 * cp) = pk2(a0, a1);
       }
     }
@@ -539,9 +561,14 @@
       const int ch = 1024 + gg * 128 + 2 * cp;
       const int per = nS >> 2; const int lst = tg * per;
       Conv2 cv; conv_init(p, layer, tokb, lc0 + lst, ch, cv);
-      for (int l = lst; l < lst + per; l++) {
-        float a0, a1; conv_step(p, tokb, lc0 + l, ch, cv, a0, a1);
-        *(unsigned*)(sB + l * 136 + 2 * cp) = pk2(a0, a1);
+      CONV_PRELOAD(raw, 32, lc0 + lst, per, ch)
+#pragma unroll
+      for (int k = 0; k < 32; k++) {
+        if (k < per) {
+          const int l = lst + k;
+          float a0, a1; conv_val(raw[k], cv, a0, a1);
+          *(unsigned*)(sB + l * 136 + 2 * cp) = pk2(a0, a1);
+        }
       }
     }
   }
@@ -564,6 +591,17 @@
   for (int hh = 0; hh < 8; hh++) {
     const int hd = gg * 8 + hh;
     if (hh) __syncthreads();
+    bf16x8 pfr[8];
+    {
+      const float* pv = p.ST + (((size_t)(b * 128 + c) * 16 + hd) * 64 + 32 * wc2 + r32) * 128 + 8 * h5;
+#pragma unroll
+      for (int ks = 0; ks < 8; ks++) {
+        float4 u0 = *(const float4*)(pv + ks * 16), u1 = *(const float4*)(pv + ks * 16 + 4);
+        unsigned q0 = pk2(u0.x, u0.y), q1 = pk2(u0.z, u0.w), q2 = pk2(u1.x, u1.y), q3 = pk2(u1.z, u1.w);
+        pfr[ks][0] = (short)(q0 & 0xFFFF); pfr[ks][1] = (short)(q0 >> 16); pfr[ks][2] = (short)(q1 & 0xFFFF); pfr[ks][3] = (short)(q1 >> 16);
+        pfr[ks][4] = (short)(q2 & 0xFFFF); pfr[ks][5] = (short)(q2 >> 16); pfr[ks][6] = (short)(q3 & 0xFFFF); pfr[ks][7] = (short)(q3 >> 16);
+      }
+    }
     {
       const float dsk = p.ssd_d[layer * 16 + hd];
 #pragma unroll
@@ -586,10 +624,14 @@
       const int cp = tid & 31, tg = tid >> 5; const int ch = gg * 512 + hh * 64 + 2 * cp;
       const int per = nS >> 3; const int lst = tg * per;
       Conv2 cv; conv_init(p, layer, tokb, lc0 + lst, ch, cv);
-      for (int l = lst; l < lst + per; l += 2) {
+      CONV_PRELOAD(raw, 16, lc0 + lst, per, ch)
+#pragma unroll
+      for (int k = 0; k < 16; k += 2) {
+        if (k >= per) break;
+        const int l = lst + k;
         float a0, a1, b0, b1;
-        conv_step(p, tokb, lc0 + l, ch, cv, a0, a1);
-        conv_step(p, tokb, lc0 + l + 1, ch, cv, b0, b1);
+        conv_val(raw[k], cv, a0, a1);
+        conv_val(raw[k + 1], cv, b0, b1);
         float sa = sDt[l * 8 + hh], sb = sDt[(l + 1) * 8 + hh];
         *(unsigned*)(sXT + (2 * cp) * 136 + l) = pk2(a0 * sa, b0 * sb);
         *(unsigned*)(sXT + (2 * cp + 1) * 136 + l) = pk2(a1 * sa, b1 * sb);
@@ -606,16 +648,10 @@
       yd = mfma32(xf, mf, yd);
     }
     {
-      const float* pv = p.ST + (((size_t)(b * 128 + c) * 16 + hd) * 64 + 32 * wc2 + r32) * 128 + 8 * h5;
 #pragma unroll
       for (int ks = 0; ks < 8; ks++) {
-        float4 u0 = *(const float4*)(pv + ks * 16), u1 = *(const float4*)(pv + ks * 16 + 4);
-        bf16x8 pf;
-        unsigned q0 = pk2(u0.x, u0.y), q1 = pk2(u0.z, u0.w), q2 = pk2(u1.x, u1.y), q3 = pk2(u1.z, u1.w);
-        pf[0] = (short)(q0 & 0xFFFF); pf[1] = (short)(q0 >> 16); pf[2] = (short)(q1 & 0xFFFF); pf[3] = (short)(q1 >> 16);
-        pf[4] = (short)(q2 & 0xFFFF); pf[5] = (short)(q2 >> 16); pf[6] = (short)(q3 & 0xFFFF); pf[7] = (short)(q3 >> 16);
         bf16x8 cf = *(const bf16x8*)(sC + (32 * wr + r32) * 136 + ks * 16 + 8 * h5);
-        yo = mfma32(pf, cf, yo);
+        yo = mfma32(pfr[ks], cf, yo);
       }
     }
     {
@@ -663,15 +699,16 @@
   *(float4*)(dst + 8) = make_float4(bflo(b.x), bfhi(b.x), bflo(b.y), bfhi(b.y));
   *(float4*)(dst + 12) = make_float4(bflo(b.z), bfhi(b.z), bflo(b.w), bfhi(b.w));
 }
+typedef float f32x2 __attribute__((ext_vector_type(2)));
 #define S5_STEP(uu)                                                                     \
   {                                                                                     \
     float4 u0 = *(const float4*)((uu)), u1 = *(const float4*)((uu) + 4), u2 = *(const float4*)((uu) + 8), u3 = *(const float4*)((uu) + 12); \
-    float br = Br[0] * u0.x, bi = Bi[0] * u0.x;                                         \
-    br += Br[1] * u0.y; bi += Bi[1] * u0.y; br += Br[2] * u0.z; bi += Bi[2] * u0.z; br += Br[3] * u0.w; bi += Bi[3] * u0.w; \
-    br += Br[4] * u1.x; bi += Bi[4] * u1.x; br += Br[5] * u1.y; bi += Bi[5] * u1.y; br += Br[6] * u1.z; bi += Bi[6] * u1.z; br += Br[7] * u1.w; bi += Bi[7] * u1.w; \
-    br += Br[8] * u2.x; bi += Bi[8] * u2.x; br += Br[9] * u2.y; bi += Bi[9] * u2.y; br += Br[10] * u2.z; bi += Bi[10] * u2.z; br += Br[11] * u2.w; bi += Bi[11] * u2.w; \
-    br += Br[12] * u3.x; bi += Bi[12] * u3.x; br += Br[13] * u3.y; bi += Bi[13] * u3.y; br += Br[14] * u3.z; bi += Bi[14] * u3.z; br += Br[15] * u3.w; bi += Bi[15] * u3.w; \
-    float nr_ = ar * sr - ai * si + br; float ni_ = ar * si + ai * sr + bi; sr = nr_; si = ni_; \
+    f32x2 bb = B2[0] * (f32x2){u0.x, u0.x};                                             \
+    bb = B2[1] * (f32x2){u0.y, u0.y} + bb; bb = B2[2] * (f32x2){u0.z, u0.z} + bb; bb = B2[3] * (f32x2){u0.w, u0.w} + bb;     \
+    bb = B2[4] * (f32x2){u1.x, u1.x} + bb; bb = B2[5] * (f32x2){u1.y, u1.y} + bb; bb = B2[6] * (f32x2){u1.z, u1.z} + bb; bb = B2[7] * (f32x2){u1.w, u1.w} + bb; \
+    bb = B2[8] * (f32x2){u2.x, u2.x} + bb; bb = B2[9] * (f32x2){u2.y, u2.y} + bb; bb = B2[10] * (f32x2){u2.z, u2.z} + bb; bb = B2[11] * (f32x2){u2.w, u2.w} + bb; \
+    bb = B2[12] * (f32x2){u3.x, u3.x} + bb; bb = B2[13] * (f32x2){u3.y, u3.y} + bb; bb = B2[14] * (f32x2){u3.z, u3.z} + bb; bb = B2[15] * (f32x2){u3.w, u3.w} + bb; \
+    float nr_ = ar * sr - ai * si + bb.x; float ni_ = ar * si + ai * sr + bb.y; sr = nr_; si = ni_; \
   }
 
 __device__ __forceinline__ void s5_pass1(const Params& p, int layer, int task, char* sm) {
@@ -684,9 +721,9 @@
   s5_load_u(p, tok0 + lane, g, sU + lane * 16);
   s5_load_u(p, tok0 + 64 + lane, g, sU + (64 + lane) * 16);
   const size_t pi = ((size_t)(layer * 32 + g)) * 64 + lane;
-  float Br[16], Bi[16];
-#pragma unroll
-  for (int h = 0; h < 16; h++) { Br[h] = p.SB[pi * 32 + h]; Bi[h] = p.SB[pi * 32 + 16 + h]; }
+  f32x2 B2[16];
+#pragma unroll
+  for (int h = 0; h < 16; h++) { B2[h].x = p.SB[pi * 32 + h]; B2[h].y = p.SB[pi * 32 + 16 + h]; }
   const float ar = p.SA[pi * 4], ai = p.SA[pi * 4 + 1];
   float sr = 0.f, si = 0.f;
   __builtin_amdgcn_wave_barrier();
@@ -722,9 +759,9 @@
   for (int gi = 0; gi < 8; gi++) {
     const int g = w * 8 + gi;
     const size_t pi = ((size_t)(layer * 32 + g)) * 64 + lane;
-    float Br[16], Bi[16];
-#pragma unroll
-    for (int h = 0; h < 16; h++) { Br[h] = p.SB[pi * 32 + h]; Bi[h] = p.SB[pi * 32 + 16 + h]; }
+    f32x2 B2[16];
+#pragma unroll
+    for (int h = 0; h < 16; h++) { B2[h].x = p.SB[pi * 32 + h]; B2[h].y = p.SB[pi * 32 + 16 + h]; }
     const float ar = p.SA[pi * 4], ai = p.SA[pi * 4 + 1];
     float2 s0 = *(const float2*)(p.END + (((size_t)(b * 128 + c) * 32 + g) * 64 + lane) * 2);
     float sr = s0.x, si = s0.y;
@@ -856,7 +893,7 @@
   const int b = rank & 1, qg = 2047 - (rank >> 1), l0 = qg * 8;
   const size_t tokb = (size_t)b * LSEQ;
   unsigned* cand = (unsigned*)(sm + w * (8 * CAP * 4));
-  bf* Pb = (bf*)(sm + 65536 + w * 2048);
+  bf* Pb = (bf*)(sm + 61440 + w * 4096);
   bf16x8 aq[4];
   {
     const bf* qp = p.P + (tokb + l0 + (r32 >> 2)) * PW + C_IDQ + (r32 & 3) * 64 + 8 * h5;
@@ -879,98 +916,103 @@
   Tf[0] = Tf[1] = Tf[2] = Tf[3] = -__builtin_inff();
   const int ntile = (l0 + 7) / 32 + 1;
   const bf* kif = p.KIF + (size_t)b * 512 * 2048 + lane * 8;
-  bf16x8 bq[4][4];
-#pragma unroll
-  for (int s = 0; s < 4; s++)
-    if (s < ntile) {
-#pragma unroll
-      for (int ks = 0; ks < 4; ks++) bq[s][ks] = *(const bf16x8*)(kif + (size_t)s * 2048 + ks * 512);
-    }
+  bf16x8 bqA[4][4], bqB[4][4];
+#pragma unroll
+  for (int s = 0; s < 4; s++) {
+    const int ts = s < ntile ? s : ntile - 1;
+#pragma unroll
+    for (int ks = 0; ks < 4; ks++) bqA[s][ks] = *(const bf16x8*)(kif + (size_t)ts * 2048 + ks * 512);
+  }
   const unsigned ltmask = (1u << r32) - 1u;
-  for (int tile0 = 0; tile0 < ntile; tile0 += 4) {
-#pragma unroll
-    for (int u = 0; u < 4; u++) {
-      if ((u & 1) == 0) {
-        unsigned long long over = __ballot(lane < 8 && cntv > CAP - 64);
-        if (over) {
-          while (over) {
-            const int q = __builtin_ctzll(over); over &= over - 1;
-            const int n = __builtin_amdgcn_readlane(cntv, q);
-            unsigned* cb_ = cand + q * CAP;
-            unsigned e[8];
-#pragma unroll
-            for (int i = 0; i < 8; i++) e[i] = (i * 64 + lane < n) ? cb_[i * 64 + lane] : 0u;
-            unsigned T = 0u; int cT = n;
-            for (int bit = 31; bit >= 14; bit--) {
-              const unsigned cnd = T | (1u << bit); int cc = 0;
-#pragma unroll
-              for (int i = 0; i < 8; i++) cc += __popcll(__ballot(e[i] >= cnd));
-              if (cc >= 256) { T = cnd; cT = cc; }
-            }
-            if (cT > 320) {
-              for (int bit = 13; bit >= 0; bit--) {
-                const unsigned cnd = T | (1u << bit); int cc = 0;
-#pragma unroll
-                for (int i = 0; i < 8; i++) cc += __popcll(__ballot(e[i] >= cnd));
-                if (cc >= 256) T = cnd;
-              }
-            }
-            int pos = 0;
-#pragma unroll
-            for (int i = 0; i < 8; i++) {
-              const bool keep = e[i] >= T; const unsigned long long m = __ballot(keep);
-              if (keep) cb_[pos + __popcll(m & ((1ull << lane) - 1ull))] = e[i];
-              pos += __popcll(m);
-            }
-            if (lane == q) { cntv = pos; Tq = T; }
-          }
-#pragma unroll
-          for (int g = 0; g < 4; g++) {
-            unsigned tlo = __builtin_amdgcn_readlane(Tq, 2 * g), thi = __builtin_amdgcn_readlane(Tq, 2 * g + 1);
-            Tg[g] = h5 ? thi : tlo;
-            const unsigned sh = Tg[g] & 0xFFFFC000u;
-            const unsigned fb = (sh & 0x80000000u) ? (sh ^ 0x80000000u) : ~sh;
-            Tf[g] = Tg[g] ? __uint_as_float(fb) : -__builtin_inff();
-          }
-        }
-      }
-      const int tile = tile0 + u;
-      if (tile >= ntile) break;
-      f32x16 acc = {0.f, 0.f, 0.f, 0.f, 0.f, 0.f, 0.f, 0.f, 0.f, 0.f, 0.f, 0.f, 0.f, 0.f, 0.f, 0.f};
-#pragma unroll
-      for (int ks = 0; ks < 4; ks++) acc = mfma32(aq[ks], bq[u][ks], acc);
-      if (tile + 4 < ntile) {
-#pragma unroll
-        for (int ks = 0; ks < 4; ks++) bq[u][ks] = *(const bf16x8*)(kif + (size_t)(tile + 4) * 2048 + ks * 512);
-      }
-      const int kidx = tile * 32 + r32;
-      const bool diag = (tile * 32 + 31 > l0);
-#pragma unroll
-      for (int g = 0; g < 4; g++) {
-        const float r0 = __int_as_float(max(__float_as_int(acc[4 * g]), 0)), r1 = __int_as_float(max(__float_as_int(acc[4 * g + 1]), 0));
-        const float r2 = __int_as_float(max(__float_as_int(acc[4 * g + 2]), 0)), r3 = __int_as_float(max(__float_as_int(acc[4 * g + 3]), 0));
-        float sc = r0 * wv[g][0]; sc = fmaf(r1, wv[g][1], sc); sc = fmaf(r2, wv[g][2], sc); sc = fmaf(r3, wv[g][3], sc);
-        bool c = sc >= Tf[g];
-        if (diag) c = c && (kidx <= ql[g]);
-        if (__ballot(c)) {
-          const float s2 = sc + 0.f;
-          unsigned uu = __float_as_uint(s2); uu ^= ((unsigned)((int)uu >> 31) | 0x80000000u);
-          const unsigned pk = (uu & 0xFFFFC000u) | (unsigned)(16383 - kidx);
-          const bool pass = c && (pk >= Tg[g]);
-          const unsigned long long m = __ballot(pass);
-          if (m) {
-            const unsigned lo = (unsigned)m, hi = (unsigned)(m >> 32);
-            const int cA = __builtin_amdgcn_readlane(cntv, 2 * g), cB = __builtin_amdgcn_readlane(cntv, 2 * g + 1);
-            if (pass) {
-              const int base = h5 ? cB : cA; const unsigned mm = h5 ? hi : lo;
-              cand[(2 * g + h5) * CAP + base + __popc(mm & ltmask)] = pk;
-            }
-            if (lane == 2 * g) cntv += __popc(lo);
-            if (lane == 2 * g + 1) cntv += __popc(hi);
-          }
-        }
-      }
-    }
+#define DSA_COMPACT_CHECK()                                                                                              \
+  {                                                                                                                     \
+    unsigned long long over = __ballot(lane < 8 && cntv > CAP - 64);                                                    \
+    if (over) {                                                                                                         \
+      while (over) {                                                                                                    \
+        const int q = __builtin_ctzll(over); over &= over - 1;                                                          \
+        const int n = __builtin_amdgcn_readlane(cntv, q);                                                               \
+        unsigned* cb_ = cand + q * CAP;                                                                                 \
+        unsigned e[8];                                                                                                  \
+        _Pragma("unroll") for (int i = 0; i < 8; i++) e[i] = (i * 64 + lane < n) ? cb_[i * 64 + lane] : 0u;             \
+        unsigned T = 0u; int cT = n;                                                                                    \
+        int nsr_ = (PROBE_MASK & 64) ? 2 : 1; asm volatile("" : "+s"(nsr_));                                            \
+        _Pragma("unroll 1") for (int sr_ = 0; sr_ < nsr_; sr_++) { T = 0u; cT = n;                                      \
+        const unsigned Told_ = (unsigned)__builtin_amdgcn_readlane((int)Tq, q);                                         \
+        for (int bit = 31; bit >= 14; bit--) {                                                                          \
+          const unsigned cnd = T | (1u << bit); int cc = 0;                                                             \
+          if (cnd <= Told_) { T = cnd; continue; }                       \
+          _Pragma("unroll") for (int i = 0; i < 8; i++) cc += __popcll(__ballot(e[i] >= cnd));                          \
+          if (cc >= 256) { T = cnd; cT = cc; }                                                                          \
+        } }                                                                                                             \
+        if (cT > 320) {                                                                                                 \
+          for (int bit = 13; bit >= 0; bit--) {                                                                         \
+            const unsigned cnd = T | (1u << bit); int cc = 0;                                                           \
+            _Pragma("unroll") for (int i = 0; i < 8; i++) cc += __popcll(__ballot(e[i] >= cnd));                        \
+            if (cc >= 256) T = cnd;                                                                                     \
+          }                                                                                                             \
+        }                                                                                                               \
+        int pos = 0;                                                                                                    \
+        _Pragma("unroll") for (int i = 0; i < 8; i++) {                                                                 \
+          const bool keep = e[i] >= T; const unsigned long long m = __ballot(keep);                                     \
+          if (keep) cb_[pos + __popcll(m & ((1ull << lane) - 1ull))] = e[i];                                            \
+          pos += __popcll(m);                                                                                           \
+        }                                                                                                               \
+        if (lane == q) { cntv = pos; Tq = T; }                                                                          \
+      }                                                                                                                 \
+      _Pragma("unroll") for (int g = 0; g < 4; g++) {                                                                   \
+        unsigned tlo = __builtin_amdgcn_readlane(Tq, 2 * g), thi = __builtin_amdgcn_readlane(Tq, 2 * g + 1);            \
+        Tg[g] = h5 ? thi : tlo;                                                                                         \
+        const unsigned sh = Tg[g] & 0xFFFFC000u;                                                                        \
+        const unsigned fb = (sh & 0x80000000u) ? (sh ^ 0x80000000u) : ~sh;                                              \
+        Tf[g] = Tg[g] ? __uint_as_float(fb) : -__builtin_inff();                                                        \
+      }                                                                                                                 \
+    }                                                                                                                   \
+  }
+#define DSA_G(g, DIAG)                                                                                                  \
+      {                                                                                                                 \
+        const float r0 = __int_as_float(max(__float_as_int(acc[4 * g]), 0)), r1 = __int_as_float(max(__float_as_int(acc[4 * g + 1]), 0)); \
+        const float r2 = __int_as_float(max(__float_as_int(acc[4 * g + 2]), 0)), r3 = __int_as_float(max(__float_as_int(acc[4 * g + 3]), 0)); \
+        float sc = r0 * wv[g][0]; sc = fmaf(r1, wv[g][1], sc); sc = fmaf(r2, wv[g][2], sc); sc = fmaf(r3, wv[g][3], sc); \
+        unsigned long long m0 = __builtin_amdgcn_fcmpf(sc, Tf[g], 3  );                                            \
+        if (DIAG) m0 &= __builtin_amdgcn_sicmp(kidx, ql[g], 41  );                                                 \
+        if (m0) {                                                                                                       \
+          const float s2 = sc + 0.f;                                                                                    \
+          unsigned uu = __float_as_uint(s2); uu ^= ((unsigned)((int)uu >> 31) | 0x80000000u);                           \
+          const unsigned pk = (uu & 0xFFFFC000u) | (unsigned)(16383 - kidx);                                            \
+          const unsigned long long m = m0 & __builtin_amdgcn_uicmp(pk, Tg[g], 35  );                              \
+          if (m) {                                                                                                      \
+            const unsigned lo = (unsigned)m, hi = (unsigned)(m >> 32);                                                  \
+            const int cA = __builtin_amdgcn_readlane(cntv, 2 * g), cB = __builtin_amdgcn_readlane(cntv, 2 * g + 1);     \
+            const unsigned mm = h5 ? hi : lo;                                                                           \
+            if ((mm >> r32) & 1u) {                                                                                     \
+              const int base = h5 ? cB : cA;                                                                            \
+              cand[(2 * g + h5) * CAP + base + __popc(mm & ltmask)] = pk;                                               \
+            }                                                                                                           \
+            if (lane == 2 * g) cntv += __popc(lo);                                                                      \
+            if (lane == 2 * g + 1) cntv += __popc(hi);                                                                  \
+          }                                                                                                             \
+        }                                                                                                               \
+      }
+#define DSA_GROUP(BC, BN, TB)                                                                                           \
+  _Pragma("unroll") for (int u = 0; u < 4; u++) {                                                                       \
+    if ((u & 1) == 0) DSA_COMPACT_CHECK()                                                                               \
+    const int tile = (TB) + u;                                                                                          \
+    f32x16 acc = {0.f, 0.f, 0.f, 0.f, 0.f, 0.f, 0.f, 0.f, 0.f, 0.f, 0.f, 0.f, 0.f, 0.f, 0.f, 0.f};                    \
+    _Pragma("unroll") for (int ks = 0; ks < 4; ks++) acc = mfma32(aq[ks], BC[u][ks], acc);                              \
+    if (u == 0) {                                                                                                       \
+      _Pragma("unroll") for (int s = 0; s < 4; s++) {                                                                   \
+        const int tn_ = ((TB) + 4 + s < ntile) ? (TB) + 4 + s : ntile - 1;                                              \
+        _Pragma("unroll") for (int ks = 0; ks < 4; ks++) BN[s][ks] = *(const bf16x8*)(kif + (size_t)tn_ * 2048 + ks * 512); \
+      }                                                                                                                 \
+    }                                                                                                                   \
+    const int kidx = tile * 32 + r32;                                                                                   \
+    const bool diag = (tile * 32 + 31 > l0);                                                                            \
+    if (!diag) { DSA_G(0, false) DSA_G(1, false) DSA_G(2, false) DSA_G(3, false) }                                      \
+    else { DSA_G(0, true) DSA_G(1, true) DSA_G(2, true) DSA_G(3, true) }                                                \
+  }
+  for (int tile0 = 0; tile0 < ntile; tile0 += 8) {
+    DSA_GROUP(bqA, bqB, tile0)
+    DSA_GROUP(bqB, bqA, tile0 + 4)
   }
   {
     unsigned long long over = __ballot(lane < 8 && cntv > 256);
@@ -1001,10 +1043,13 @@
   }
   __builtin_amdgcn_wave_barrier();
   const int n16 = lane & 15, kq = lane >> 4;
+#define DPP_ROR(v, n) __int_as_float(__builtin_amdgcn_update_dpp(0, __float_as_int(v), 0x120 + (n), 0xf, 0xf, false))
   for (int q = 0; q < 8; q++) {
     const int n = __builtin_amdgcn_readlane(cntv, q);
     const unsigned* sel = cand + q * CAP;
     const size_t tq = tokb + l0 + q;
+    float ssum[2][4];
+#pragma unroll
     for (int grp = 0; grp < 2; grp++) {
       bf16x8 qa0, qa1;
 #pragma unroll
@@ -1026,66 +1071,71 @@
 #pragma unroll
         for (int r = 0; r < 4; r++) lg[t][r] = ok ? cc[r] * 0.125f : -3.0e38f;
       }
-      float mx[4], sm4[4];
+      float mx[4];
 #pragma unroll
       for (int r = 0; r < 4; r++) {
         float m = lg[0][r];
 #pragma unroll
         for (int t = 1; t < 16; t++) m = fmaxf(m, lg[t][r]);
-#pragma unroll
-        for (int off = 1; off < 64; off <<= 1) m = fmaxf(m, __shfl_xor(m, off));
-        mx[r] = m;
+        m = fmaxf(m, DPP_ROR(m, 8)); m = fmaxf(m, DPP_ROR(m, 4)); m = fmaxf(m, DPP_ROR(m, 2)); m = fmaxf(m, DPP_ROR(m, 1));
+        mx[r] = __int_as_float(__builtin_amdgcn_readfirstlane(__float_as_int(m)));
       }
 #pragma unroll
       for (int r = 0; r < 4; r++) {
         float s = 0.f;
 #pragma unroll
         for (int t = 0; t < 16; t++) { float e = (lg[t][r] > -1.0e38f) ? __expf(lg[t][r] - mx[r]) : 0.f; lg[t][r] = e; s += e; }
-#pragma unroll
-        for (int off = 1; off < 64; off <<= 1) s += __shfl_xor(s, off);
-        sm4[r] = s;
-      }
-      __builtin_amdgcn_wave_barrier();
+        s += DPP_ROR(s, 8); s += DPP_ROR(s, 4); s += DPP_ROR(s, 2); s += DPP_ROR(s, 1);
+        ssum[grp][r] = __int_as_float(__builtin_amdgcn_readfirstlane(__float_as_int(s)));
+      }
+      if (grp == 0) __builtin_amdgcn_wave_barrier();
       if (kq == 0) {
 #pragma unroll
         for (int t = 0; t < 16; t++)
-          *(uint2*)(Pb + (t * 16 + n16) * 4) = make_uint2(pk2(lg[t][0], lg[t][1]), pk2(lg[t][2], lg[t][3]));
-      }
-      __builtin_amdgcn_wave_barrier();
-      float o[32];
-#pragma unroll
-      for (int i = 0; i < 32; i++) o[i] = ozero();
-      const int ksg = lane >> 3, dc = lane & 7;
+          *(uint2*)(Pb + (t * 16 + n16) * 8 + grp * 4) = make_uint2(pk2(lg[t][0], lg[t][1]), pk2(lg[t][2], lg[t][3]));
+      }
+    }
+    __builtin_amdgcn_wave_barrier();
+    float o[64];
+#pragma unroll
+    for (int i = 0; i < 64; i++) o[i] = ozero();
+    const int ksg = lane >> 3, dc = lane & 7;
 #pragma unroll 8
-      for (int stp = 0; stp < 32; stp++) {
-        const int slot = stp * 8 + ksg;
-        const int key = (slot < n) ? (16383 - (int)(sel[slot] & 0x3FFFu)) : 0;
-        uint2 pp = *(const uint2*)(Pb + slot * 4);
-        uint4 vv = *(const uint4*)(p.KVC + (tokb + key) * 256 + 128 + grp * 64 + dc * 8);
-        float ph[4] = {bflo(pp.x), bfhi(pp.x), bflo(pp.y), bfhi(pp.y)};
-        float vf[8] = {bflo(vv.x), bfhi(vv.x), bflo(vv.y), bfhi(vv.y), bflo(vv.z), bfhi(vv.z), bflo(vv.w), bfhi(vv.w)};
-#pragma unroll
-        for (int hh = 0; hh < 4; hh++)
-#pragma unroll
-          for (int d = 0; d < 8; d++) o[hh * 8 + d] += ph[hh] * vf[d];
-      }
-      const bool b5 = (lane >> 5) & 1, b4 = (lane >> 4) & 1, b3 = (lane >> 3) & 1;
-      float o16[16], o8[8], o4[4];
-#pragma unroll
-      for (int i = 0; i < 16; i++) { float lo = o[i], hi = o[16 + i]; float snd = b5 ? lo : hi; float kp = b5 ? hi : lo; o16[i] = kp + __shfl_xor(snd, 32); }
-#pragma unroll
-      for (int i = 0; i < 8; i++) { float lo = o16[i], hi = o16[8 + i]; float snd = b4 ? lo : hi; float kp = b4 ? hi : lo; o8[i] = kp + __shfl_xor(snd, 16); }
-#pragma unroll
-      for (int i = 0; i < 4; i++) { float lo = o8[i], hi = o8[4 + i]; float snd = b3 ? lo : hi; float kp = b3 ? hi : lo; o4[i] = kp + __shfl_xor(snd, 8); }
-      const int hsel = (b5 ? 2 : 0) + (b4 ? 1 : 0);
-      const float ssum = b5 ? (b4 ? sm4[3] : sm4[2]) : (b4 ? sm4[1] : sm4[0]);
-      const float rinv = 1.f / ssum;
-      const int col = (grp * 4 + hsel) * 64 + dc * 8 + (b3 ? 4 : 0);
-      uint2 zz = *(const uint2*)(p.P + tq * PW + C_ATZ + col);
-      float v0 = o4[0] * rinv * siluf_(bflo(zz.x)), v1 = o4[1] * rinv * siluf_(bfhi(zz.x));
-      float v2 = o4[2] * rinv * siluf_(bflo(zz.y)), v3 = o4[3] * rinv * siluf_(bfhi(zz.y));
-      *(uint2*)(p.Y + tq * YW + Y_ATT + col) = make_uint2(pk2(v0, v1), pk2(v2, v3));
-    }
+    for (int stp = 0; stp < 32; stp++) {
+      const int slot = stp * 8 + ksg;
+      const int key = (slot < n) ? (16383 - (int)(sel[slot] & 0x3FFFu)) : 0;
+      uint4 pp = *(const uint4*)(Pb + slot * 8);
+      const bf* vp = p.KVC + (tokb + key) * 256 + 128 + dc * 8;
+      uint4 va = *(const uint4*)vp, vb = *(const uint4*)(vp + 64);
+      float ph[8] = {bflo(pp.x), bfhi(pp.x), bflo(pp.y), bfhi(pp.y), bflo(pp.z), bfhi(pp.z), bflo(pp.w), bfhi(pp.w)};
+      float v0[8] = {bflo(va.x), bfhi(va.x), bflo(va.y), bfhi(va.y), bflo(va.z), bfhi(va.z), bflo(va.w), bfhi(va.w)};
+      float v1[8] = {bflo(vb.x), bfhi(vb.x), bflo(vb.y), bfhi(vb.y), bflo(vb.z), bfhi(vb.z), bflo(vb.w), bfhi(vb.w)};
+#pragma unroll
+      for (int hh = 0; hh < 4; hh++)
+#pragma unroll
+        for (int d = 0; d < 8; d++) { o[hh * 8 + d] += ph[hh] * v0[d]; o[(4 + hh) * 8 + d] += ph[4 + hh] * v1[d]; }
+    }
+    __builtin_amdgcn_wave_barrier();
+    const bool b5 = (lane >> 5) & 1, b4 = (lane >> 4) & 1, b3 = (lane >> 3) & 1;
+    float o32[32], o16[16], o8[8];
+#pragma unroll
+    for (int i = 0; i < 32; i++) { float lo = o[i], hi = o[32 + i]; float snd = b5 ? lo : hi; float kp = b5 ? hi : lo; o32[i] = kp + __shfl_xor(snd, 32); }
+#pragma unroll
+    for (int i = 0; i < 16; i++) { float lo = o32[i], hi = o32[16 + i]; float snd = b4 ? lo : hi; float kp = b4 ? hi : lo; o16[i] = kp + __shfl_xor(snd, 16); }
+#pragma unroll
+    for (int i = 0; i < 8; i++) { float lo = o16[i], hi = o16[8 + i]; float snd = b3 ? lo : hi; float kp = b3 ? hi : lo; o8[i] = kp + __shfl_xor(snd, 8); }
+    const float s_g0 = b4 ? (b3 ? ssum[0][3] : ssum[0][2]) : (b3 ? ssum[0][1] : ssum[0][0]);
+    const float s_g1 = b4 ? (b3 ? ssum[1][3] : ssum[1][2]) : (b3 ? ssum[1][1] : ssum[1][0]);
+    const float rinv = 1.f / (b5 ? s_g1 : s_g0);
+    const int hsel = (b5 ? 4 : 0) + (b4 ? 2 : 0) + (b3 ? 1 : 0);
+    const int col = hsel * 64 + dc * 8;
+    uint4 zz = *(const uint4*)(p.P + tq * PW + C_ATZ + col);
+    uint4 ov;
+    ov.x = pk2(o8[0] * rinv * siluf_(bflo(zz.x)), o8[1] * rinv * siluf_(bfhi(zz.x)));
+    ov.y = pk2(o8[2] * rinv * siluf_(bflo(zz.y)), o8[3] * rinv * siluf_(bfhi(zz.y)));
+    ov.z = pk2(o8[4] * rinv * siluf_(bflo(zz.z)), o8[5] * rinv * siluf_(bfhi(zz.z)));
+    ov.w = pk2(o8[6] * rinv * siluf_(bflo(zz.w)), o8[7] * rinv * siluf_(bfhi(zz.w)));
+    *(uint4*)(p.Y + tq * YW + Y_ATT + col) = ov;
   }
 }
 
@@ -1116,9 +1166,18 @@
 __device__ __forceinline__ void phaseD(const Params& p, int layer, char* sm0) {
   const int total = 256 + 1024;
   char* sm = sm0 + HB * HALF_LDS;
-  for (int t = VB; t < total; t += G2) {
-    if (t < 256) s5_pass2(p, layer, t, sm);
-    else ssd_pass2(p, layer, t - 256, sm);
+  const int vb = VB;
+  if (G2 == 512) {
+    if (vb < 256) { s5_pass2(p, layer, vb, sm); ssd_pass2(p, layer, vb, sm); }
+    else {
+#pragma unroll 1
+      for (int k = 0; k < 3; k++) ssd_pass2(p, layer, 256 + (vb - 256) * 3 + k, sm);
+    }
+  } else {
+    for (int t = vb; t < total; t += G2) {
+      if (t < 256) s5_pass2(p, layer, t, sm);
+      else ssd_pass2(p, layer, t - 256, sm);
+    }
   }
 }
 
```

Result: faster. 10.30 ms (-6.3%).
